# Kernel optimization log

Hardware: AMD Instinct MI355X
Metric: run time of the kernel (lower is better)

Reference implementation:

```python
"""One inference step of a hybrid diffusion / flow-matching backbone (DEPTH layers, shared weights).

Each layer: adaLN modulation (shift/scale/gate from SiLU(cond) @ w_mod), sandwich RMSNorm, a
parallel-branch token mixer (A: GQA with per-head q/k RMSNorm and 2-D axial rotary; B: bidirectional
multi-scale retention, chunkwise-recurrent; C: multi-head latent attention with low-rank KV and a
decoupled 2-D rotary key) fed by ONE combined input projection, branch outputs projected to D_MODEL,
merged by per-channel sigmoid gates, then one output projection; then a squared-ReLU MLP.
Context tokens are an un-noised prefix through the same weights: modulated by c_ctx, they read only
context; latent tokens read latent + all context keys in one softmax, and retention scans over latent
start from the final context states of the same direction.

Inputs:
  x_prompt (BATCH, SEQ, D_MODEL)             context tokens of new requests (group i)
  x_sample (DEC_BATCH, DEC_SEQ, D_MODEL)     noisy latent tokens, 64-wide grid (group ii)
  c        (DEC_BATCH, D_MODEL)              conditioning vectors of group ii
  cache_attn_k / cache_attn_v (DEC_BATCH, DEPTH, PAST_LEN, A_KV_HEADS, HEAD_DIM)
  state_ret_fwd / state_ret_bwd (DEC_BATCH, DEPTH, B_HEADS, B_QK_DIM, B_V_DIM)
  cache_mla_ckv   (DEC_BATCH, DEPTH, PAST_LEN, C_KV_RANK)
  cache_mla_krope (DEC_BATCH, DEPTH, PAST_LEN, C_ROPE_DIM)
  c_ctx (D_MODEL,) learned context modulation vector; then per-layer weights stacked on a DEPTH axis.
Output tuple:
  (y_prompt (BATCH, SEQ, D_MODEL), y_sample (DEC_BATCH, DEC_SEQ, D_MODEL),
   new_attn_k (BATCH, DEPTH, SEQ, A_KV_HEADS, HEAD_DIM), new_attn_v (same),
   new_ret_fwd (BATCH, DEPTH, B_HEADS, B_QK_DIM, B_V_DIM), new_ret_bwd (same),
   new_mla_ckv (BATCH, DEPTH, SEQ, C_KV_RANK), new_mla_krope (BATCH, DEPTH, SEQ, C_ROPE_DIM))
"""
import jax, jax.numpy as jnp
from jax import lax

D_MODEL = 2048
BATCH = 16
SEQ = 256
DEPTH = 4
DEC_BATCH = 2
DEC_SEQ = 4096
PAST_LEN = 512

GRID_W = 64
HEAD_DIM = 128
ROPE_THETA = 10000.0
EPS = 1e-6
Q_BLOCK = 128
A_HEADS = 8
A_KV_HEADS = 2
B_HEADS = 4
B_QK_DIM = 128
B_V_DIM = 256
B_CHUNK = 128
C_HEADS = 8
C_Q_RANK = 512
C_KV_RANK = 256
C_NOPE_DIM = 128
C_ROPE_DIM = 64
C_V_DIM = 128
D_FF = 4 * D_MODEL
N_BRANCH = 3
A_Q_W = A_HEADS * HEAD_DIM
A_KV_W = A_KV_HEADS * HEAD_DIM
B_QK_W = B_HEADS * B_QK_DIM
B_V_W = B_HEADS * B_V_DIM
GATE_W = N_BRANCH * D_MODEL
IN_WIDTH = A_Q_W + 2 * A_KV_W + 2 * B_QK_W + 2 * B_V_W + C_Q_RANK + C_KV_RANK + C_ROPE_DIM + GATE_W


def rms_norm(x, g):
    xf = x.astype(jnp.float32)
    y = xf * lax.rsqrt(jnp.mean(xf * xf, axis=-1, keepdims=True) + EPS)
    return (y * g.astype(jnp.float32)).astype(x.dtype)


def grid_positions(n_tokens):
    rows = n_tokens // GRID_W
    row = jnp.repeat(jnp.arange(rows, dtype=jnp.int32), GRID_W)
    col = jnp.tile(jnp.arange(GRID_W, dtype=jnp.int32), rows)
    return row, col


def rope_1d(x, pos):
    half = x.shape[-1] // 2
    inv = ROPE_THETA ** (-jnp.arange(half, dtype=jnp.float32) / half)
    ang = pos.astype(jnp.float32)[:, None] * inv[None, :]
    cos = jnp.cos(ang)[None, :, None, :]
    sin = jnp.sin(ang)[None, :, None, :]
    x1 = x[..., :half].astype(jnp.float32)
    x2 = x[..., half:].astype(jnp.float32)
    return jnp.concatenate([x1 * cos - x2 * sin, x2 * cos + x1 * sin], axis=-1).astype(x.dtype)


def rope_2d(x, row, col):
    h = x.shape[-1] // 2
    return jnp.concatenate([rope_1d(x[..., :h], row), rope_1d(x[..., h:], col)], axis=-1)


def block_attention(q, k, v, scale):
    b, nq, hq, dq = q.shape
    g = k.shape[2]
    rep = hq // g
    nblk = nq // Q_BLOCK
    qb = q.reshape(b, nblk, Q_BLOCK, g, rep, dq).transpose(1, 0, 2, 3, 4, 5)

    def one_block(qblk):
        s = jnp.einsum('bqgrd,bkgd->bgrqk', qblk, k, preferred_element_type=jnp.float32) * scale
        p = jax.nn.softmax(s, axis=-1).astype(v.dtype)
        return jnp.einsum('bgrqk,bkge->bqgre', p, v)

    o = lax.map(one_block, qb)
    return o.transpose(1, 0, 2, 3, 4, 5).reshape(b, nq, hq, v.shape[-1])


def retention_scan(q, k, v, log_gamma, s0):
    b, n, h, dk = q.shape
    dv = v.shape[-1]
    nc = n // B_CHUNK
    qc = q.reshape(b, nc, B_CHUNK, h, dk).astype(jnp.float32)
    kc = k.reshape(b, nc, B_CHUNK, h, dk).astype(jnp.float32) * (dk ** -0.5)
    vc = v.reshape(b, nc, B_CHUNK, h, dv).astype(jnp.float32)
    lg = log_gamma.astype(jnp.float32)
    idx = jnp.arange(B_CHUNK, dtype=jnp.float32)
    diff = idx[:, None] - idx[None, :]
    decay_in = jnp.where(diff[None] >= 0, jnp.exp(jnp.maximum(diff, 0.0)[None] * lg[:, None, None]), 0.0)
    q_decay = jnp.exp((idx + 1.0)[None, :] * lg[:, None])
    k_decay = jnp.exp((B_CHUNK - 1.0 - idx)[None, :] * lg[:, None])
    chunk_decay = jnp.exp(B_CHUNK * lg)
    scores = jnp.einsum('bnihd,bnjhd->bnhij', qc, kc) * decay_in
    o_inner = jnp.einsum('bnhij,bnjhe->bnihe', scores, vc)
    kv = jnp.einsum('bnjhd,hj,bnjhe->bnhde', kc, k_decay, vc)

    def step(s, kv_n):
        return chunk_decay[None, :, None, None] * s + kv_n, s

    s_final, s_prev = lax.scan(step, s0.astype(jnp.float32), jnp.moveaxis(kv, 1, 0))
    s_prev = jnp.moveaxis(s_prev, 0, 1)
    o_cross = jnp.einsum('bnihd,bnhde->bnihe', qc, s_prev) * q_decay.T[None, None, :, :, None]
    o = (o_inner + o_cross).reshape(b, n, h, dv).astype(v.dtype)
    return o, s_final


def bidir_retention(q, k, v, lg_f, lg_b, s0_f, s0_b):
    o_f, s_f = retention_scan(q, k, v, lg_f, s0_f)
    o_b, s_b = retention_scan(q[:, ::-1], k[:, ::-1], v[:, ::-1], lg_b, s0_b)
    return o_f + o_b[:, ::-1], s_f, s_b


def mixer(h, p, pos, ctx):
    b, n, _ = h.shape
    widths = [A_Q_W, A_KV_W, A_KV_W, B_QK_W, B_QK_W, B_V_W, B_V_W, C_Q_RANK, C_KV_RANK, C_ROPE_DIM]
    offsets = []
    acc = 0
    for w in widths:
        acc += w
        offsets.append(acc)
    proj = h @ p['w_in']
    a_q, a_k, a_v, b_q, b_k, b_v, b_g, c_ql, c_kvl, c_kr, gates = jnp.split(proj, offsets, axis=-1)

    a_q = rms_norm(a_q.reshape(b, n, A_HEADS, HEAD_DIM), p['attn_q_norm'])
    a_k = rms_norm(a_k.reshape(b, n, A_KV_HEADS, HEAD_DIM), p['attn_k_norm'])
    a_v = a_v.reshape(b, n, A_KV_HEADS, HEAD_DIM)
    b_q = b_q.reshape(b, n, B_HEADS, B_QK_DIM)
    b_k = b_k.reshape(b, n, B_HEADS, B_QK_DIM)
    b_v = b_v.reshape(b, n, B_HEADS, B_V_DIM)
    lg_f = jax.nn.log_sigmoid(p['ret_decay_fwd'].astype(jnp.float32))
    lg_b = jax.nn.log_sigmoid(p['ret_decay_bwd'].astype(jnp.float32))
    cq = rms_norm(c_ql, p['mla_q_norm']) @ p['w_mla_uq']
    cq = cq.reshape(b, n, C_HEADS, C_NOPE_DIM + C_ROPE_DIM)
    q_nope, q_rope = cq[..., :C_NOPE_DIM], cq[..., C_NOPE_DIM:]
    ckv = rms_norm(c_kvl, p['mla_kv_norm'])
    krope = c_kr

    if pos is None:
        keys_a, vals_a = a_k, a_v
        s0_f = jnp.zeros((b, B_HEADS, B_QK_DIM, B_V_DIM), jnp.float32)
        s0_b = s0_f
        ckv_all, krope_all = ckv, krope
    else:
        row, col = pos
        ctx_k, ctx_v, s0_f, s0_b, ctx_ckv, ctx_krope = ctx
        a_q = rope_2d(a_q, row, col)
        keys_a = jnp.concatenate([rope_2d(a_k, row, col), ctx_k.astype(a_k.dtype)], axis=1)
        vals_a = jnp.concatenate([a_v, ctx_v.astype(a_v.dtype)], axis=1)
        b_q = rope_2d(b_q, row, col)
        b_k = rope_2d(b_k, row, col)
        q_rope = rope_2d(q_rope, row, col)
        krope_lat = rope_2d(krope[:, :, None, :], row, col)[:, :, 0, :]
        ckv_all = jnp.concatenate([ckv, ctx_ckv.astype(ckv.dtype)], axis=1)
        krope_all = jnp.concatenate([krope_lat, ctx_krope.astype(krope.dtype)], axis=1)

    o_a = block_attention(a_q, keys_a, vals_a, HEAD_DIM ** -0.5).reshape(b, n, A_Q_W)

    o_b, s_f, s_b = bidir_retention(b_q, b_k, b_v, lg_f, lg_b, s0_f, s0_b)
    o_b = rms_norm(o_b, p['ret_gn'].reshape(B_HEADS, B_V_DIM)).reshape(b, n, B_V_W)
    o_b = jax.nn.silu(b_g) * o_b

    nk = ckv_all.shape[1]
    kv_up = (ckv_all @ p['w_mla_ukv']).reshape(b, nk, C_HEADS, C_NOPE_DIM + C_V_DIM)
    k_nope, v_c = kv_up[..., :C_NOPE_DIM], kv_up[..., C_NOPE_DIM:]
    k_c = jnp.concatenate([k_nope, jnp.broadcast_to(krope_all[:, :, None, :], (b, nk, C_HEADS, C_ROPE_DIM))], axis=-1)
    q_c = jnp.concatenate([q_nope, q_rope], axis=-1)
    o_c = block_attention(q_c, k_c, v_c, (C_NOPE_DIM + C_ROPE_DIM) ** -0.5).reshape(b, n, C_HEADS * C_V_DIM)

    g = jax.nn.sigmoid(gates.reshape(b, n, N_BRANCH, D_MODEL))
    merged = (g[:, :, 0] * (o_a @ p['w_branch_a'])
              + g[:, :, 1] * (o_b @ p['w_branch_b'])
              + g[:, :, 2] * (o_c @ p['w_branch_c']))
    out = merged @ p['w_out']
    if pos is None:
        return out, (a_k, a_v, s_f, s_b, ckv, krope)
    return out, None


def layer(x, mod, p, pos, ctx):
    shift1, scale1, gate1, shift2, scale2, gate2 = jnp.split(mod[:, None, :].astype(x.dtype), 6, axis=-1)
    h = rms_norm(x, p['g_pre_mix']) * (1.0 + scale1) + shift1
    m, new_ctx = mixer(h, p, pos, ctx)
    x = x + gate1 * rms_norm(m, p['g_post_mix'])
    h = rms_norm(x, p['g_pre_mlp']) * (1.0 + scale2) + shift2
    f = jnp.square(jax.nn.relu(h @ p['w_mlp_up'])) @ p['w_mlp_down']
    x = x + gate2 * rms_norm(f, p['g_post_mlp'])
    return x, new_ctx


def _normal(k, shape, scale):
    return jax.random.normal(k, shape, jnp.float32) * scale


def setup_inputs(seed: int = 0) -> dict:
    key = jax.random.key(seed)
    ks = jax.random.split(key, 40)
    D = D_MODEL
    base_decay = jnp.log(2.0 ** (5.0 + jnp.arange(B_HEADS, dtype=jnp.float32)) - 1.0)
    return {
        'x_prompt': _normal(ks[0], (BATCH, SEQ, D), 1.0),
        'x_sample': _normal(ks[1], (DEC_BATCH, DEC_SEQ, D), 1.0),
        'c': _normal(ks[2], (DEC_BATCH, D), 1.0),
        'cache_attn_k': _normal(ks[3], (DEC_BATCH, DEPTH, PAST_LEN, A_KV_HEADS, HEAD_DIM), 1.0),
        'cache_attn_v': _normal(ks[4], (DEC_BATCH, DEPTH, PAST_LEN, A_KV_HEADS, HEAD_DIM), 1.0),
        'state_ret_fwd': _normal(ks[5], (DEC_BATCH, DEPTH, B_HEADS, B_QK_DIM, B_V_DIM), 0.3),
        'state_ret_bwd': _normal(ks[6], (DEC_BATCH, DEPTH, B_HEADS, B_QK_DIM, B_V_DIM), 0.3),
        'cache_mla_ckv': _normal(ks[7], (DEC_BATCH, DEPTH, PAST_LEN, C_KV_RANK), 1.0),
        'cache_mla_krope': _normal(ks[8], (DEC_BATCH, DEPTH, PAST_LEN, C_ROPE_DIM), 1.0),
        'c_ctx': _normal(ks[9], (D,), 1.0),
        'w_mod': _normal(ks[10], (DEPTH, D, 6 * D), 0.5 * D ** -0.5),
        'b_mod': _normal(ks[11], (DEPTH, 6 * D), 0.02),
        'g_pre_mix': 1.0 + _normal(ks[12], (DEPTH, D), 0.02),
        'g_post_mix': 1.0 + _normal(ks[13], (DEPTH, D), 0.02),
        'g_pre_mlp': 1.0 + _normal(ks[14], (DEPTH, D), 0.02),
        'g_post_mlp': 1.0 + _normal(ks[15], (DEPTH, D), 0.02),
        'w_in': _normal(ks[16], (DEPTH, D, IN_WIDTH), D ** -0.5),
        'attn_q_norm': 1.0 + _normal(ks[17], (DEPTH, HEAD_DIM), 0.02),
        'attn_k_norm': 1.0 + _normal(ks[18], (DEPTH, HEAD_DIM), 0.02),
        'ret_decay_fwd': base_decay[None, :] + _normal(ks[19], (DEPTH, B_HEADS), 0.1),
        'ret_decay_bwd': base_decay[None, :] + _normal(ks[20], (DEPTH, B_HEADS), 0.1),
        'ret_gn': 1.0 + _normal(ks[21], (DEPTH, B_V_W), 0.02),
        'mla_q_norm': 1.0 + _normal(ks[22], (DEPTH, C_Q_RANK), 0.02),
        'mla_kv_norm': 1.0 + _normal(ks[23], (DEPTH, C_KV_RANK), 0.02),
        'w_mla_uq': _normal(ks[24], (DEPTH, C_Q_RANK, C_HEADS * (C_NOPE_DIM + C_ROPE_DIM)), C_Q_RANK ** -0.5),
        'w_mla_ukv': _normal(ks[25], (DEPTH, C_KV_RANK, C_HEADS * (C_NOPE_DIM + C_V_DIM)), C_KV_RANK ** -0.5),
        'w_branch_a': _normal(ks[26], (DEPTH, A_Q_W, D), A_Q_W ** -0.5),
        'w_branch_b': _normal(ks[27], (DEPTH, B_V_W, D), B_V_W ** -0.5),
        'w_branch_c': _normal(ks[28], (DEPTH, C_HEADS * C_V_DIM, D), (C_HEADS * C_V_DIM) ** -0.5),
        'w_out': _normal(ks[29], (DEPTH, D, D), D ** -0.5),
        'w_mlp_up': _normal(ks[30], (DEPTH, D, D_FF), D ** -0.5),
        'w_mlp_down': _normal(ks[31], (DEPTH, D_FF, D), D_FF ** -0.5),
    }


def reference(x_prompt, x_sample, c, cache_attn_k, cache_attn_v, state_ret_fwd, state_ret_bwd,
              cache_mla_ckv, cache_mla_krope, c_ctx, w_mod, b_mod, g_pre_mix, g_post_mix,
              g_pre_mlp, g_post_mlp, w_in, attn_q_norm, attn_k_norm, ret_decay_fwd, ret_decay_bwd,
              ret_gn, mla_q_norm, mla_kv_norm, w_mla_uq, w_mla_ukv, w_branch_a, w_branch_b,
              w_branch_c, w_out, w_mlp_up, w_mlp_down):
    row, col = grid_positions(x_sample.shape[1])
    y_p = x_prompt
    y_s = x_sample
    ak_l, av_l, sf_l, sb_l, ckv_l, kr_l = [], [], [], [], [], []
    for l in range(DEPTH):
        p = {
            'g_pre_mix': g_pre_mix[l], 'g_post_mix': g_post_mix[l],
            'g_pre_mlp': g_pre_mlp[l], 'g_post_mlp': g_post_mlp[l],
            'w_in': w_in[l], 'attn_q_norm': attn_q_norm[l], 'attn_k_norm': attn_k_norm[l],
            'ret_decay_fwd': ret_decay_fwd[l], 'ret_decay_bwd': ret_decay_bwd[l], 'ret_gn': ret_gn[l],
            'mla_q_norm': mla_q_norm[l], 'mla_kv_norm': mla_kv_norm[l],
            'w_mla_uq': w_mla_uq[l], 'w_mla_ukv': w_mla_ukv[l],
            'w_branch_a': w_branch_a[l], 'w_branch_b': w_branch_b[l], 'w_branch_c': w_branch_c[l],
            'w_out': w_out[l], 'w_mlp_up': w_mlp_up[l], 'w_mlp_down': w_mlp_down[l],
        }
        mod_ctx = (jax.nn.silu(c_ctx) @ w_mod[l] + b_mod[l])[None, :]
        y_p, (ak, av, sf, sb, ckv, kr) = layer(y_p, mod_ctx, p, None, None)
        ak_l.append(ak); av_l.append(av); sf_l.append(sf); sb_l.append(sb); ckv_l.append(ckv); kr_l.append(kr)
        mod_lat = jax.nn.silu(c) @ w_mod[l] + b_mod[l]
        ctx = (cache_attn_k[:, l], cache_attn_v[:, l], state_ret_fwd[:, l], state_ret_bwd[:, l],
               cache_mla_ckv[:, l], cache_mla_krope[:, l])
        y_s, _ = layer(y_s, mod_lat, p, (row, col), ctx)
    new_attn_k = jnp.stack(ak_l, axis=1)
    new_attn_v = jnp.stack(av_l, axis=1)
    new_ret_fwd = jnp.stack(sf_l, axis=1)
    new_ret_bwd = jnp.stack(sb_l, axis=1)
    new_mla_ckv = jnp.stack(ckv_l, axis=1)
    new_mla_krope = jnp.stack(kr_l, axis=1)
    return (y_p, y_s, new_attn_k, new_attn_v, new_ret_fwd, new_ret_bwd, new_mla_ckv, new_mla_krope)
```

## Files before the change

kernel.hip:

```cpp
#include <hip/hip_runtime.h>
#include <cstdio>
#include <cstdint>

#define LAS __attribute__((address_space(3)))
#define GAS __attribute__((address_space(1)))
typedef unsigned short bf16_t;
typedef short bf16x8 __attribute__((ext_vector_type(8)));
typedef short s16x4 __attribute__((ext_vector_type(4)));
typedef float f32x4 __attribute__((ext_vector_type(4)));
typedef float f32x2 __attribute__((ext_vector_type(2)));
typedef float f32x16 __attribute__((ext_vector_type(16)));
typedef unsigned u32x4 __attribute__((ext_vector_type(4)));
typedef unsigned u32x2 __attribute__((ext_vector_type(2)));

constexpr int DM = 2048, NCTX = 4096, NLAT = 8192, NTOK = 12288, DEPTH = 4, DFF = 8192;
constexpr int NPROJ = 11776;
constexpr int PADE = 64;
constexpr int LDP = NPROJ + PADE, LDH = DM + PADE, LDU = DFF + PADE, LDO = 1024 + PADE, LDCQ = 1536 + PADE, LDKV = 2048 + PADE;
constexpr int C_AQ = 0, C_AK = 1024, C_AV = 1280, C_BQ = 1536, C_BK = 2048, C_BV = 2560, C_BG = 3584, C_CQL = 4608, C_CKV = 5120, C_CKR = 5376, C_GATE = 5632;
constexpr int NALL = 13312;
constexpr int KVL = 4608;
constexpr float EPS = 1e-6f;
constexpr int NWAVES = 8, NTHR = 512;

constexpr size_t WS_CTL = 0, CTL_BYTES = 1u << 20;
constexpr size_t WS_MOD = CTL_BYTES;
constexpr size_t WS_WIN = 2u << 20;
constexpr size_t SZ_WIN = (size_t)NPROJ * LDH * 2;
constexpr size_t WS_WUQ = WS_WIN + 4 * SZ_WIN;
constexpr size_t SZ_WUQ = (size_t)1536 * 512 * 2;
constexpr size_t WS_WUKV = WS_WUQ + 4 * SZ_WUQ;
constexpr size_t SZ_WUKV = (size_t)2048 * 256 * 2;
constexpr size_t WS_WBR = WS_WUKV + 4 * SZ_WUKV;
constexpr size_t SZ_WBR1 = (size_t)2048 * LDO * 2;
constexpr size_t WS_WOUT = WS_WBR + 12 * SZ_WBR1;
constexpr size_t SZ_WOUT = (size_t)2048 * LDH * 2;
constexpr size_t WS_WUP = WS_WOUT + 4 * SZ_WOUT;
constexpr size_t SZ_WUP = (size_t)8192 * LDH * 2, SZ_WDN = (size_t)2048 * LDU * 2;
constexpr size_t WS_WDN = WS_WUP + 4 * SZ_WUP;
constexpr size_t WS_H = WS_WDN + 4 * SZ_WDN;
constexpr size_t WS_PROJ = WS_H + (size_t)NTOK * LDH * 2;
constexpr size_t WS_KA = WS_PROJ + (size_t)NTOK * LDP * 2;
constexpr size_t WS_VA = WS_KA + (size_t)NALL * 256 * 2;
constexpr size_t WS_CKV = WS_VA + (size_t)NALL * 256 * 2;
constexpr size_t WS_KROPE = WS_CKV + (size_t)NALL * 256 * 2;
constexpr size_t WS_CQ = WS_KROPE + (size_t)NALL * 64 * 2;
constexpr size_t WS_KVUP = WS_CQ + (size_t)NTOK * LDCQ * 2;
constexpr size_t WS_OABC = WS_KVUP + (size_t)NALL * LDKV * 2;
constexpr size_t SZ_O1 = (size_t)NTOK * LDO * 2;
constexpr size_t WS_MERGED = WS_OABC + 3 * SZ_O1;
constexpr size_t WS_PART = WS_MERGED + (size_t)NTOK * LDH * 2;
constexpr size_t SZ_PART1 = (size_t)NTOK * DM * 4;
constexpr size_t WS_END = WS_PART + 2 * SZ_PART1;
constexpr size_t RET_ST = 32768;
constexpr size_t WS_RKV = WS_PART;
constexpr size_t WS_RS = WS_PART + (size_t)96 * 4 * 2 * RET_ST * 4;
static_assert(WS_RS + (size_t)96 * 4 * 2 * RET_ST * 2 <= WS_END, "ws map");

constexpr int LDS_BYTES = 147456;
constexpr int LDSCTL_OFF = 131072;
constexpr int LDS_RS_OFF = 131072 + 1024;
constexpr int LDS_WSCR_OFF = 131072 + 2048;

__device__ __forceinline__ unsigned cvt_pk_bf16(float lo, float hi) { unsigned r; asm volatile("v_cvt_pk_bf16_f32 %0, %1, %2" : "=v"(r) : "v"(lo), "v"(hi)); return r; }
__device__ __forceinline__ float bf_lo(unsigned u) { return __uint_as_float(u << 16); }
__device__ __forceinline__ float bf_hi(unsigned u) { return __uint_as_float(u & 0xffff0000u); }
template <int X> __device__ __forceinline__ float swz_xor(float v) { return __int_as_float(__builtin_amdgcn_ds_swizzle(__float_as_int(v), 0x1f | (X << 10))); }
__device__ __forceinline__ float wave_sum(float v) {
    v += swz_xor<1>(v); v += swz_xor<2>(v); v += swz_xor<4>(v); v += swz_xor<8>(v); v += swz_xor<16>(v);
    auto rr = __builtin_amdgcn_permlane32_swap(__float_as_uint(v), __float_as_uint(v), false, false);
    return __uint_as_float(rr[0]) + __uint_as_float(rr[1]);
}
__device__ __forceinline__ float fast_exp(float x) { return __builtin_amdgcn_exp2f(x * 1.4426950408889634f); }
__device__ __forceinline__ float sigmoidf_(float x) { return __builtin_amdgcn_rcpf(1.0f + fast_exp(-x)); }
__device__ __forceinline__ float siluf_(float x) { return x * sigmoidf_(x); }
#define LDS_WAIT() asm volatile("s_waitcnt lgkmcnt(0)" ::: "memory")
#define VM_WAIT() asm volatile("s_waitcnt vmcnt(0)" ::: "memory")

#define XB_TMO      128
#define XB_XCNT(j)  (256  + 64 * (j))
#define XB_XSUB(j)  (1280 + 64 * (j))
#define XB_XGEN(j)  (2304 + 64 * (j))
#define XB_TOP      3328
#define XB_TOPGEN   3392
#define XCD_BAR_WORDS 3456
#define XB_SPIN_CAP (1u << 22)
__device__ __forceinline__ unsigned xb_ld(unsigned* p)              { return __hip_atomic_load(p, __ATOMIC_RELAXED, __HIP_MEMORY_SCOPE_AGENT); }
__device__ __forceinline__ unsigned xb_add(unsigned* p, unsigned v) { return __hip_atomic_fetch_add(p, v, __ATOMIC_RELAXED, __HIP_MEMORY_SCOPE_AGENT); }
__device__ __forceinline__ unsigned xb_xcc_id() { return (unsigned)__builtin_amdgcn_s_getreg((3 << 11) | 20) & 0xFu; }
#define XB_SPIN(cond, bar) do { unsigned _sp = 0; while (cond) { __builtin_amdgcn_s_sleep(1); \
    if ((++_sp & 255u) == 0u) { if (xb_ld(&(bar)[XB_TMO])) break; if (_sp > XB_SPIN_CAP) { atomicAdd(&(bar)[XB_TMO], 1u); break; } } } } while (0)
struct XcdBarrier { unsigned* bar; unsigned x; volatile LAS unsigned* st; };
__device__ __forceinline__ XcdBarrier xcd_barrier_post(unsigned* bar, volatile LAS unsigned* st) {
    XcdBarrier b; b.bar = bar; b.x = xb_xcc_id(); b.st = st;
    if (threadIdx.x == 0) (void)xb_add(&bar[XB_XCNT(b.x)], 1u);
    return b;
}
__device__ __forceinline__ void xcd_barrier_complete(unsigned* bar, unsigned x, unsigned& nloc, unsigned& nx) {
    const unsigned G = gridDim.x * gridDim.y * gridDim.z;
    unsigned sum, cnt, mine, sp = 0u;
    for (;;) {
        sum = 0u; cnt = 0u; mine = 0u;
#pragma unroll
        for (unsigned j = 0; j < 16; ++j) { const unsigned c = xb_ld(&bar[XB_XCNT(j)]); sum += c; cnt += (c > 0u) ? 1u : 0u; mine = (j == x) ? c : mine; }
        if (sum == G) break;
        __builtin_amdgcn_s_sleep(1);
        if ((++sp & 255u) == 0u) { if (xb_ld(&bar[XB_TMO])) break; if (sp > XB_SPIN_CAP) { atomicAdd(&bar[XB_TMO], 1u); break; } }
    }
    nloc = mine > 0u ? mine : 1u; nx = cnt > 0u ? cnt : 1u;
}
__device__ __forceinline__ void xcd_barrier(const XcdBarrier& b, const bool leader) {
    asm volatile("s_waitcnt vmcnt(0)" ::: "memory");
    __syncthreads();
    if (leader) {
        unsigned* bar = b.bar;
        __builtin_amdgcn_s_waitcnt(0);
        unsigned nloc = b.st[0], nx = b.st[1];
        if (nloc == 0u) { xcd_barrier_complete(bar, b.x, nloc, nx); b.st[0] = nloc; b.st[1] = nx; }
        const unsigned old = xb_add(&bar[XB_XSUB(b.x)], 1u);
        const unsigned gen = old / nloc;
        if (old + 1u == (gen + 1u) * nloc) {
            __builtin_amdgcn_fence(__ATOMIC_RELEASE, "agent");
            asm volatile("s_waitcnt vmcnt(0)" ::: "memory");
            const unsigned og = xb_add(&bar[XB_TOP], 1u);
            const unsigned tg = og / nx;
            if (og + 1u == (tg + 1u) * nx) xb_add(&bar[XB_TOPGEN], 1u);
            else XB_SPIN(xb_ld(&bar[XB_TOPGEN]) == tg, bar);
            __builtin_amdgcn_fence(__ATOMIC_ACQUIRE, "agent");
            xb_add(&bar[XB_XGEN(b.x)], 1u);
            asm volatile("s_waitcnt vmcnt(0)" ::: "memory");
        } else {
            XB_SPIN(xb_ld(&bar[XB_XGEN(b.x)]) == gen, bar);
            __builtin_amdgcn_fence(__ATOMIC_ACQUIRE, "agent");
            asm volatile("s_waitcnt vmcnt(0)" ::: "memory");
        }
    }
    __syncthreads();
}

namespace pg8 {
constexpr int BM = 256, BK = 64, HALF = 128, HTB = HALF * BK * 2, STAGE_BYTES = 8 * HTB, NXCD = 8, WGM = 8;
__host__ __device__ __forceinline__ int lds_byte(int r, int c) { const int st = (r >> 4) * 2 + (c >> 5), rr = r & 15, cc = c & 31, ob = rr * 64 + cc * 2; return st * 1024 + (ob ^ (((ob >> 9) & 1) << 5)); }
__host__ __device__ __forceinline__ void stage_rc(int b, int& R, int& C) { const int st = b / 1024, sb = b % 1024, swz = sb ^ (((sb >> 9) & 1) << 5); R = (st >> 1) * 16 + swz / 64; C = (st & 1) * 32 + (swz % 64) / 2; }
__host__ __device__ __forceinline__ int perm32(int rho) { const int n = rho >> 4, i = rho & 15; return 8 * (i >> 2) + 4 * n + (i & 3); }

struct Unit { int pm, pn, z; };
template <int M, int N, int NZ, bool ZINNER>
__device__ __forceinline__ bool next_unit(int k, int G, int c, Unit& u) {
    constexpr int nM = M / BM, nN = N / BM, nNx = ZINNER ? nN : nN * NZ, nwg = nM * nNx;
    int i, z;
    if (ZINNER) { i = k / NZ; z = k - i * NZ; } else { i = k; z = 0; }
    const int L = i * G + c; if (L >= nwg) return false;
    int wgid = L; { constexpr int q = nwg / NXCD, r = nwg % NXCD; const int xcd = wgid % NXCD, off = wgid / NXCD; wgid = (xcd < r ? xcd * (q + 1) : r * (q + 1) + (xcd - r) * q) + off; }
    constexpr int nig = WGM * nNx; const int gid = wgid / nig, fm = gid * WGM, gsz = (nM - fm) < WGM ? (nM - fm) : WGM;
    u.pm = fm + ((wgid % nig) % gsz); const int pnx = (wgid % nig) / gsz;
    if (ZINNER) { u.pn = pnx; u.z = z; } else { u.z = pnx / nN; u.pn = pnx - u.z * nN; }
    return true;
}

template <int ACT  > struct EpiBf16 {
    static constexpr bool PERM = true;
    bf16_t* O; int ldc; size_t zstride;
    __device__ __forceinline__ void operator()(const f32x4 (&acc)[2][2][4][2], const Unit& u, int wr, int wc, int fr, int fq) const {
        const int row0 = u.pm * BM + wr * 64 + fr; const int col0 = u.pn * BM + wc * 32 + 8 * fq; bf16_t* Oz = O + (size_t)u.z * zstride;
#pragma unroll
        for (int ai = 0; ai < 2; ++ai)
#pragma unroll
            for (int m = 0; m < 4; ++m) { bf16_t* rowp = Oz + (size_t)(row0 + ai * HALF + m * 16) * ldc + col0;
#pragma unroll
                for (int bj = 0; bj < 2; ++bj) { f32x4 v0 = acc[ai][bj][m][0], v1 = acc[ai][bj][m][1];
                    if (ACT == 1) {
#pragma unroll
                        for (int j = 0; j < 4; ++j) { const float a = fmaxf(v0[j], 0.f), b = fmaxf(v1[j], 0.f); v0[j] = a * a; v1[j] = b * b; } }
                    u32x4 w; w.x = cvt_pk_bf16(v0[0], v0[1]); w.y = cvt_pk_bf16(v0[2], v0[3]); w.z = cvt_pk_bf16(v1[0], v1[1]); w.w = cvt_pk_bf16(v1[2], v1[3]);
                    *(u32x4*)(rowp + bj * HALF) = w; } }
    }
};
struct EpiF32Z {
    static constexpr bool PERM = false;
    float* C; int ldc; size_t zstride;
    __device__ __forceinline__ void operator()(const f32x4 (&acc)[2][2][4][2], const Unit& u, int wr, int wc, int fr, int fq) const {
        const int row0 = u.pm * BM + wr * 64 + fr, col0 = u.pn * BM + wc * 32 + 4 * fq; float* Cz = C + (size_t)u.z * zstride;
#pragma unroll
        for (int ai = 0; ai < 2; ++ai)
#pragma unroll
            for (int m = 0; m < 4; ++m) { float* rowp = Cz + (size_t)(row0 + ai * HALF + m * 16) * ldc + col0;
#pragma unroll
                for (int bj = 0; bj < 2; ++bj)
#pragma unroll
                    for (int n = 0; n < 2; ++n) *(f32x4*)(rowp + bj * HALF + n * 16) = acc[ai][bj][m][n]; }
    }
};
struct EpiBranch {
    static constexpr bool PERM = true;
    const bf16_t* gates; int ldg;
    bf16_t* scr; bf16_t* O;
    __device__ __forceinline__ void operator()(const f32x4 (&acc)[2][2][4][2], const Unit& u, int wr, int wc, int fr, int fq) const {
        const int row0 = u.pm * BM + wr * 64 + fr; const int col0 = u.pn * BM + wc * 32 + 8 * fq;
#pragma unroll
        for (int ai = 0; ai < 2; ++ai)
#pragma unroll
            for (int mp = 0; mp < 2; ++mp) {
                u32x4 g[2][2], s[2][2];
#pragma unroll
                for (int mm = 0; mm < 2; ++mm)
#pragma unroll
                    for (int bj = 0; bj < 2; ++bj) { const size_t row = (size_t)(row0 + ai * HALF + (mp * 2 + mm) * 16); const int col = col0 + bj * HALF;
                        g[mm][bj] = *(const u32x4*)(gates + row * ldg + (size_t)u.z * 2048 + col);
                        if (u.z != 0) s[mm][bj] = *(const u32x4*)(scr + row * 2048 + col); }
#pragma unroll
                for (int mm = 0; mm < 2; ++mm)
#pragma unroll
                    for (int bj = 0; bj < 2; ++bj) { const int m = mp * 2 + mm; const size_t row = (size_t)(row0 + ai * HALF + m * 16); const int col = col0 + bj * HALF;
                        const u32x4 gg = g[mm][bj]; f32x4 v0 = acc[ai][bj][m][0], v1 = acc[ai][bj][m][1];
                        v0[0] *= sigmoidf_(bf_lo(gg.x)); v0[1] *= sigmoidf_(bf_hi(gg.x)); v0[2] *= sigmoidf_(bf_lo(gg.y)); v0[3] *= sigmoidf_(bf_hi(gg.y));
                        v1[0] *= sigmoidf_(bf_lo(gg.z)); v1[1] *= sigmoidf_(bf_hi(gg.z)); v1[2] *= sigmoidf_(bf_lo(gg.w)); v1[3] *= sigmoidf_(bf_hi(gg.w));
                        if (u.z != 0) { const u32x4 ss = s[mm][bj]; v0[0] += bf_lo(ss.x); v0[1] += bf_hi(ss.x); v0[2] += bf_lo(ss.y); v0[3] += bf_hi(ss.y);
                            v1[0] += bf_lo(ss.z); v1[1] += bf_hi(ss.z); v1[2] += bf_lo(ss.w); v1[3] += bf_hi(ss.w); }
                        u32x4 w; w.x = cvt_pk_bf16(v0[0], v0[1]); w.y = cvt_pk_bf16(v0[2], v0[3]); w.z = cvt_pk_bf16(v1[0], v1[1]); w.w = cvt_pk_bf16(v1[2], v1[3]);
                        if (u.z != 2) *(u32x4*)(scr + row * 2048 + col) = w; else *(u32x4*)(O + row * LDH + col) = w; }
            }
    }
};

template <class Epi, int M, int N, int LDA, int LDB, int KU, int NZ, bool ZINNER, size_t AZS, size_t BZS, bool ALIGN_EPI = true>
__device__ __forceinline__ void gemm_phase(LAS unsigned char* lds, const int tid, const void* Aptr, const void* Bptr, int G, int c, const Epi& E) {
    const char* const Abase = (const char*)Aptr; const char* const Bbase = (const char*)Bptr;
    const int wid = __builtin_amdgcn_readfirstlane(tid >> 6), lane = tid & 63, wr = wid >> 2, wc = wid & 3, fr = lane & 15, fq = lane >> 4;
    constexpr int nt = KU / BK;
    unsigned voffA[2], voffB[2];
#pragma unroll
    for (int i = 0; i < 2; ++i) { int R, C; stage_rc(tid * 16 + i * 8192, R, C); const int Rb = Epi::PERM ? ((R & ~31) + perm32(R & 31)) : R;
        voffA[i] = (unsigned)(R * LDA + C) * 2u; voffB[i] = (unsigned)(Rb * LDB + C) * 2u; }
    constexpr size_t kstep = (size_t)(BK * 2);
    constexpr size_t hstepA = (size_t)HALF * LDA * 2, hstepB = (size_t)HALF * LDB * 2;
    constexpr size_t tstepA = 2 * hstepA, tstepB = 2 * hstepB;
    const unsigned ldsw = (unsigned)wid * 1024u;
    const int aoff = lds_byte(wr * 64 + fr, fq * 8), boff = lds_byte(wc * 32 + fr, fq * 8);
#define PG8_SA(b, h) (((b) * 2 + (h)) * HTB)
#define PG8_SB(b, h) ((4 + (b) * 2 + (h)) * HTB)
#define PG8_STAGE(bufoff, gbase, voff) do { _Pragma("unroll") for (int _i = 0; _i < 2; ++_i) \
        __builtin_amdgcn_global_load_lds((const unsigned*)((const char*)(gbase) + (voff)[_i]), (LAS unsigned*)(lds + (bufoff) + ldsw + _i * 8192), 16, 0, 0); } while (0)
#define PG8_LDA(dst, b, h) do { _Pragma("unroll") for (int m = 0; m < 4; ++m) _Pragma("unroll") for (int k = 0; k < 2; ++k) dst[m][k] = *(const LAS bf16x8*)(lds + PG8_SA(b, h) + aoff + m * 2048 + k * 1024); } while (0)
#define PG8_LDB(dst, b, h) do { _Pragma("unroll") for (int n = 0; n < 2; ++n) _Pragma("unroll") for (int k = 0; k < 2; ++k) dst[n][k] = *(const LAS bf16x8*)(lds + PG8_SB(b, h) + boff + n * 2048 + k * 1024); } while (0)
#define PG8_MMA(ai, bj, At, Bt) do { __builtin_amdgcn_s_setprio(1); _Pragma("unroll") for (int m = 0; m < 4; ++m) _Pragma("unroll") for (int n = 0; n < 2; ++n) _Pragma("unroll") for (int k = 0; k < 2; ++k) \
        acc[ai][bj][m][n] = __builtin_amdgcn_mfma_f32_16x16x32_bf16(Bt[n][k], At[m][k], acc[ai][bj][m][n], 0, 0, 0); __builtin_amdgcn_s_setprio(0); } while (0)
#define PG8_WAIT_V(n) asm volatile("s_waitcnt vmcnt(" #n ")" ::: "memory")
#define PG8_WAIT_L(n) asm volatile("s_waitcnt lgkmcnt(" #n ")" ::: "memory")
#define PG8_BAR __builtin_amdgcn_s_barrier()
#define PG8_SCHED __builtin_amdgcn_sched_barrier(0)
    Unit cur, nxt; int ui = 0;
    if (!next_unit<M, N, NZ, ZINNER>(0, G, c, cur)) return;
    f32x4 acc[2][2][4][2];
#pragma unroll
    for (int a = 0; a < 2; ++a)
#pragma unroll
        for (int b = 0; b < 2; ++b)
#pragma unroll
            for (int m = 0; m < 4; ++m)
#pragma unroll
                for (int n = 0; n < 2; ++n) acc[a][b][m][n] = (f32x4){0.f, 0.f, 0.f, 0.f};
    bf16x8 At[4][2], B0[2][2], B1[2][2];
    const char* cA = Abase + (size_t)cur.z * AZS + (size_t)cur.pm * tstepA; const char* cB = Bbase + (size_t)cur.z * BZS + (size_t)cur.pn * tstepB;
    PG8_STAGE(PG8_SB(0, 0), cB, voffB); PG8_STAGE(PG8_SB(0, 1), cB + hstepB, voffB); PG8_STAGE(PG8_SA(0, 0), cA, voffA); PG8_STAGE(PG8_SA(0, 1), cA + hstepA, voffA);
    if (wr == 1) PG8_BAR;
    PG8_WAIT_V(2); PG8_BAR;
    PG8_STAGE(PG8_SB(1, 0), cB + kstep, voffB); PG8_STAGE(PG8_SA(1, 0), cA + kstep, voffA); PG8_STAGE(PG8_SB(1, 1), cB + hstepB + kstep, voffB);
    PG8_WAIT_V(6); PG8_BAR;
    for (;;) {
        const bool has_next = next_unit<M, N, NZ, ZINNER>(ui + 1, G, c, nxt);
        const char* nA = has_next ? Abase + (size_t)nxt.z * AZS + (size_t)nxt.pm * tstepA : cA; const char* nB = has_next ? Bbase + (size_t)nxt.z * BZS + (size_t)nxt.pn * tstepB : cB;
#pragma nounroll
        for (int t = 0; t < nt; t += 2) {
            const bool last = (t == nt - 2);
            const char* a1 = cA + (size_t)(t + 1) * kstep;
            const char* a2 = last ? nA : cA + (size_t)(t + 2) * kstep; const char* b2 = last ? nB : cB + (size_t)(t + 2) * kstep;
            const char* a3 = a2 + kstep; const char* b3 = b2 + kstep;
            PG8_LDB(B0, 0, 0); PG8_LDB(B1, 0, 1); PG8_SCHED; PG8_LDA(At, 0, 0); PG8_STAGE(PG8_SA(1, 1), a1 + hstepA, voffA);
            PG8_WAIT_V(8); PG8_WAIT_L(0); PG8_BAR; PG8_MMA(0, 0, At, B0); PG8_MMA(0, 1, At, B1); PG8_BAR; PG8_SCHED;
            PG8_LDA(At, 0, 1); PG8_STAGE(PG8_SB(0, 0), b2, voffB); PG8_STAGE(PG8_SB(0, 1), b2 + hstepB, voffB); PG8_STAGE(PG8_SA(0, 0), a2, voffA);
            PG8_WAIT_V(8); PG8_WAIT_L(0); PG8_BAR; PG8_MMA(1, 0, At, B0); PG8_MMA(1, 1, At, B1); PG8_BAR; PG8_SCHED;
            PG8_LDB(B0, 1, 0); PG8_LDB(B1, 1, 1); PG8_SCHED; PG8_LDA(At, 1, 0); PG8_STAGE(PG8_SA(0, 1), a2 + hstepA, voffA);
            PG8_WAIT_V(8); PG8_WAIT_L(0); PG8_BAR; PG8_MMA(0, 0, At, B0); PG8_MMA(0, 1, At, B1); PG8_BAR; PG8_SCHED;
            PG8_LDA(At, 1, 1); PG8_STAGE(PG8_SB(1, 0), b3, voffB); PG8_STAGE(PG8_SB(1, 1), b3 + hstepB, voffB); PG8_STAGE(PG8_SA(1, 0), a3, voffA);
            PG8_WAIT_V(8); PG8_WAIT_L(0); PG8_BAR; PG8_MMA(1, 0, At, B0); PG8_MMA(1, 1, At, B1); PG8_BAR; PG8_SCHED;
        }
        if constexpr (ALIGN_EPI) { if (wr == 0) PG8_BAR; }
        E(acc, cur, wr, wc, fr, fq);
        if (!has_next) break;
#pragma unroll
        for (int a = 0; a < 2; ++a)
#pragma unroll
            for (int b = 0; b < 2; ++b)
#pragma unroll
                for (int m = 0; m < 4; ++m)
#pragma unroll
                    for (int n = 0; n < 2; ++n) acc[a][b][m][n] = (f32x4){0.f, 0.f, 0.f, 0.f};
        cur = nxt; cA = nA; cB = nB; ++ui;
        if constexpr (ALIGN_EPI) { if (wr == 1) PG8_BAR; }
    }
    PG8_WAIT_V(0);
    if constexpr (!ALIGN_EPI) { if (wr == 0) PG8_BAR; }
    PG8_BAR;
#undef PG8_SA
#undef PG8_SB
#undef PG8_STAGE
#undef PG8_LDA
#undef PG8_LDB
#undef PG8_MMA
#undef PG8_WAIT_V
#undef PG8_WAIT_L
#undef PG8_BAR
#undef PG8_SCHED
}
}

namespace att {
constexpr int NW = 8, QBLK = 32, KVBLK = 64;
constexpr int SHM_T = KVBLK * 128 * 2;
#define KSWZ(row, colB) ((row) * 256 + ((colB) ^ (((row) & 7) << 4)))
#define SBAR() __builtin_amdgcn_sched_barrier(0)
__device__ __forceinline__ int crow(int r, int hi) { return (r & 3) + 8 * (r >> 2) + 4 * hi; }
__device__ __forceinline__ int v_st(int k, int c) { const int kk = (k & ~0xC) | ((k & 4) << 1) | ((k & 8) >> 1); return ((kk >> 3) * 4 + (c >> 5)) * 512 + ((kk & 7) * 32 + (c & 31)) * 2; }
__device__ __forceinline__ int v_rd_base(int lane) { return ((lane & 3) << 3) | (((lane >> 2) & 3) << 6) | (((lane >> 4) & 1) << 5) | (((lane >> 5) & 1) << 8); }
constexpr int v_rd_off(int d0, int ks, int half) { return d0 * 512 + ks * 4096 + half * 2048; }
template <int OFF> __device__ __forceinline__ s16x4 tr_read(int vb) {
    s16x4 r; asm volatile("ds_read_b64_tr_b16 %0, %1 offset:%2" : "=&v"(r) : "v"(vb), "i"(OFF) : "memory"); return r;
}
#define PKLH(L, H) (bf16x8){L[0], L[1], L[2], L[3], H[0], H[1], H[2], H[3]}
template <int D0> __device__ __forceinline__ void pv_one(f32x16& od, int vb, bf16x8 pa0, bf16x8 pa1, bf16x8 pa2, bf16x8 pa3) {
    const s16x4 l0 = tr_read<v_rd_off(D0, 0, 0)>(vb), h0 = tr_read<v_rd_off(D0, 0, 1)>(vb), l1 = tr_read<v_rd_off(D0, 1, 0)>(vb), h1 = tr_read<v_rd_off(D0, 1, 1)>(vb);
    const s16x4 l2 = tr_read<v_rd_off(D0, 2, 0)>(vb), h2 = tr_read<v_rd_off(D0, 2, 1)>(vb), l3 = tr_read<v_rd_off(D0, 3, 0)>(vb), h3 = tr_read<v_rd_off(D0, 3, 1)>(vb);
    asm volatile("s_waitcnt lgkmcnt(0)" ::: "memory"); SBAR();
    od = __builtin_amdgcn_mfma_f32_32x32x16_bf16(pa0, PKLH(l0, h0), od, 0, 0, 0);
    od = __builtin_amdgcn_mfma_f32_32x32x16_bf16(pa1, PKLH(l1, h1), od, 0, 0, 0);
    od = __builtin_amdgcn_mfma_f32_32x32x16_bf16(pa2, PKLH(l2, h2), od, 0, 0, 0);
    od = __builtin_amdgcn_mfma_f32_32x32x16_bf16(pa3, PKLH(l3, h3), od, 0, 0, 0);
}
__device__ __forceinline__ void pv_d0(f32x16* o, int vb, bf16x8 pa0, bf16x8 pa1, bf16x8 pa2, bf16x8 pa3) {
    pv_one<0>(o[0], vb, pa0, pa1, pa2, pa3); pv_one<1>(o[1], vb, pa0, pa1, pa2, pa3); pv_one<2>(o[2], vb, pa0, pa1, pa2, pa3); pv_one<3>(o[3], vb, pa0, pa1, pa2, pa3);
}
__device__ __forceinline__ void p_to_frags(const f32x16& p0, const f32x16& p1, bf16x8& pa0, bf16x8& pa1, bf16x8& pa2, bf16x8& pa3) {
#define PK4(P, BASE, OUT) do { unsigned a0 = cvt_pk_bf16(P[BASE + 0], P[BASE + 1]), a1 = cvt_pk_bf16(P[BASE + 2], P[BASE + 3]);   \
    unsigned b0 = cvt_pk_bf16(P[BASE + 4], P[BASE + 5]), b1 = cvt_pk_bf16(P[BASE + 6], P[BASE + 7]);                              \
    auto r0 = __builtin_amdgcn_permlane32_swap(a0, b0, false, false); auto r1 = __builtin_amdgcn_permlane32_swap(a1, b1, false, false); \
    u32x4 w = {r0[0], r1[0], r0[1], r1[1]}; OUT = *reinterpret_cast<bf16x8*>(&w); } while (0)
    PK4(p0, 0, pa0); PK4(p0, 8, pa1); PK4(p1, 0, pa2); PK4(p1, 8, pa3);
#undef PK4
}
template <int DQK> struct Cfg { static constexpr float SCALE = DQK == 128 ? 0.088388347648318440f : 0.072168783648703220f; static constexpr float THR = 8.f; };
template <int DQK>
__device__ __forceinline__ void partialSM(f32x16& p0, f32x16& p1, float& m_reg, float& mn, float& alpha) {
    constexpr float SCALE = Cfg<DQK>::SCALE, THR = Cfg<DQK>::THR;
    constexpr float C = SCALE * 1.4426950408889634f;
    float pmax = p0[0];
#pragma unroll
    for (int r = 1; r < 16; ++r) pmax = fmaxf(pmax, p0[r]);
#pragma unroll
    for (int r = 0; r < 16; ++r) pmax = fmaxf(pmax, p1[r]);
    { auto rr = __builtin_amdgcn_permlane32_swap(__float_as_uint(pmax), __float_as_uint(pmax), false, false);
      pmax = fmaxf(__uint_as_float(rr[0]), __uint_as_float(rr[1])); }
    if (__builtin_expect(__all(pmax - m_reg <= THR / SCALE), 1)) { mn = m_reg; alpha = 1.f; }
    else { mn = fmaxf(m_reg, pmax); alpha = __builtin_amdgcn_exp2f((m_reg - mn) * C); m_reg = mn; }
    float mnC = -mn * C;
#pragma unroll
    for (int r = 0; r < 16; ++r) p0[r] = fmaf(p0[r], C, mnC);
#pragma unroll
    for (int r = 0; r < 16; ++r) p1[r] = fmaf(p1[r], C, mnC);
#pragma unroll
    for (int r = 0; r < 16; ++r) p0[r] = __builtin_amdgcn_exp2f(p0[r]);
}
__device__ __forceinline__ void finishSM(f32x16& p0, f32x16& p1, float alpha, float& l_reg, bf16x8& pa0, bf16x8& pa1, bf16x8& pa2, bf16x8& pa3) {
#pragma unroll
    for (int r = 0; r < 16; ++r) p1[r] = __builtin_amdgcn_exp2f(p1[r]);
    float ps = 0;
#pragma unroll
    for (int r = 0; r < 16; ++r) ps += p0[r];
#pragma unroll
    for (int r = 0; r < 16; ++r) ps += p1[r];
    { auto rr = __builtin_amdgcn_permlane32_swap(__float_as_uint(ps), __float_as_uint(ps), false, false);
      ps = __uint_as_float(rr[0]) + __uint_as_float(rr[1]); }
    l_reg = l_reg * alpha + ps;
    p_to_frags(p0, p1, pa0, pa1, pa2, pa3);
}
template <int DQK>
__device__ __forceinline__ void qkt(f32x16& p0, f32x16& p1, const LAS char* Ks, const LAS char* Rs, const bf16x8* qr, int r32, int hi) {
    p0 = f32x16{}; p1 = f32x16{};
#pragma unroll
    for (int d0 = 0; d0 < 8; ++d0) { const int cb = (d0 * 16 + hi * 8) * 2;
        const bf16x8 b0 = *reinterpret_cast<const LAS bf16x8*>(Ks + KSWZ(r32, cb));
        const bf16x8 b1 = *reinterpret_cast<const LAS bf16x8*>(Ks + KSWZ(32 + r32, cb));
        p0 = __builtin_amdgcn_mfma_f32_32x32x16_bf16(b0, qr[d0], p0, 0, 0, 0);
        p1 = __builtin_amdgcn_mfma_f32_32x32x16_bf16(b1, qr[d0], p1, 0, 0, 0); }
    if constexpr (DQK == 192) {
#pragma unroll
        for (int d0 = 0; d0 < 4; ++d0) { const int cb = (d0 * 16 + hi * 8) * 2;
            const bf16x8 b0 = *reinterpret_cast<const LAS bf16x8*>(Rs + KSWZ(r32, cb));
            const bf16x8 b1 = *reinterpret_cast<const LAS bf16x8*>(Rs + KSWZ(32 + r32, cb));
            p0 = __builtin_amdgcn_mfma_f32_32x32x16_bf16(b0, qr[8 + d0], p0, 0, 0, 0);
            p1 = __builtin_amdgcn_mfma_f32_32x32x16_bf16(b1, qr[8 + d0], p1, 0, 0, 0); }
    }
}
template <int DQK> constexpr int attn_lds_bytes() { return 4 * SHM_T + (DQK == 192 ? 2 * SHM_T : 0) + NW * 64 * 4; }

template <int DQK, int LDQ, int LDK, int LDV, int LDO>
__device__ __forceinline__ void attn_body(const bf16_t* __restrict__ Qb, const bf16_t* __restrict__ Kh, const bf16_t* __restrict__ Rh, const bf16_t* __restrict__ Vh,
                                          bf16_t* __restrict__ Ob, int seq, LAS char* lds, const int tid) {
    constexpr int ND = DQK / 16;
    const int wid = tid >> 6, lane = tid & 63, r32 = lane & 31, hi = lane >> 5;
    LAS char* V_lds = lds; LAS char* K_lds = lds + 2 * SHM_T; LAS char* R_lds = lds + 4 * SHM_T;
    LAS float* wsl = (LAS float*)(lds + 4 * SHM_T + (DQK == 192 ? 2 * SHM_T : 0)) + wid * 64; LAS float* li_l = wsl; LAS float* al_l = wsl + 32;
    float m_reg = -1e30f, l_reg = 0; f32x16 o[4] = {}; bf16x8 qr[ND];
    const bf16_t* Qw = Qb + (long)(wid * QBLK + r32) * LDQ + hi * 8;
#pragma unroll
    for (int d0 = 0; d0 < ND; ++d0) qr[d0] = *reinterpret_cast<const bf16x8*>(Qw + d0 * 16);
    const int sr = tid >> 4, sc = (tid & 15) * 8, vst0 = v_st(sr, sc), vst1 = v_st(32 + sr, sc);
    const int rr = tid >> 3, rc = (tid & 7) * 8;
    const int vb0 = (int)(uintptr_t)V_lds + v_rd_base(lane);
    struct { bf16x8 vs0, vs1, ks0, ks1, rs; } sr_[2];
#define SLOAD(i, k0) do { sr_[i].vs0 = *reinterpret_cast<const bf16x8*>(&Vh[(long)((k0) + sr) * LDV + sc]); sr_[i].vs1 = *reinterpret_cast<const bf16x8*>(&Vh[(long)((k0) + 32 + sr) * LDV + sc]); \
    sr_[i].ks0 = *reinterpret_cast<const bf16x8*>(&Kh[(long)((k0) + sr) * LDK + sc]); sr_[i].ks1 = *reinterpret_cast<const bf16x8*>(&Kh[(long)((k0) + 32 + sr) * LDK + sc]); \
    if constexpr (DQK == 192) sr_[i].rs = *reinterpret_cast<const bf16x8*>(&Rh[(long)((k0) + rr) * 64 + rc]); } while (0)
#define SWRITE(b, i) do { *(LAS bf16x8*)(V_lds + (b) * SHM_T + vst0) = sr_[i].vs0; *(LAS bf16x8*)(V_lds + (b) * SHM_T + vst1) = sr_[i].vs1; const int kc = sc * 2; \
    *(LAS bf16x8*)(K_lds + (b) * SHM_T + KSWZ(sr, kc)) = sr_[i].ks0; *(LAS bf16x8*)(K_lds + (b) * SHM_T + KSWZ(32 + sr, kc)) = sr_[i].ks1; \
    if constexpr (DQK == 192) *(LAS bf16x8*)(R_lds + (b) * SHM_T + KSWZ(rr, rc * 2)) = sr_[i].rs; } while (0)
#define SWAIT() do { if constexpr (DQK == 192) asm volatile("s_waitcnt vmcnt(5)" ::: "memory"); else asm volatile("s_waitcnt vmcnt(4)" ::: "memory"); } while (0)
#define RESC(a) do { if (__any((a) < 1.f)) { if (hi == 0) al_l[r32] = (a); asm volatile("s_waitcnt lgkmcnt(0)" ::: "memory"); \
    _Pragma("unroll") for (int d = 0; d < 4; ++d) _Pragma("unroll") for (int r = 0; r < 16; ++r) o[d][r] *= al_l[crow(r, hi)]; } } while (0)
    f32x16 pA0, pA1, pB0, pB1; float mnA, mnB, alA, alB; bf16x8 pa0, pa1, pa2, pa3; const int NT = seq / KVBLK;
    constexpr int SE = 0, SO = 1;
    SLOAD(SE, 0); asm volatile("s_waitcnt vmcnt(0)" ::: "memory"); SWRITE(0, SE); __syncthreads();
    qkt<DQK>(pA0, pA1, K_lds, R_lds, qr, r32, hi); partialSM<DQK>(pA0, pA1, m_reg, mnA, alA);
    SLOAD(SO, KVBLK); if (2 < NT) SLOAD(SE, 2 * KVBLK);
    SWAIT(); SWRITE(1, SO); __syncthreads();
    for (int j = 1; j + 1 < NT; j += 2) {
        SBAR(); qkt<DQK>(pB0, pB1, K_lds + SHM_T, R_lds + SHM_T, qr, r32, hi);
        finishSM(pA0, pA1, alA, l_reg, pa0, pa1, pa2, pa3); SBAR();
        SLOAD(SO, (j + 2) * KVBLK); SBAR();
        pv_d0(o, vb0, pa0, pa1, pa2, pa3); partialSM<DQK>(pB0, pB1, m_reg, mnB, alB);
        __syncthreads(); SWAIT(); SWRITE(0, SE);
        RESC(alB); __syncthreads();
        SBAR(); qkt<DQK>(pA0, pA1, K_lds, R_lds, qr, r32, hi);
        finishSM(pB0, pB1, alB, l_reg, pa0, pa1, pa2, pa3); SBAR();
        if (j + 3 < NT) SLOAD(SE, (j + 3) * KVBLK); SBAR();
        pv_d0(o, vb0 + SHM_T, pa0, pa1, pa2, pa3); partialSM<DQK>(pA0, pA1, m_reg, mnA, alA);
        __syncthreads(); SWAIT(); SWRITE(1, SO);
        RESC(alA); __syncthreads();
    }
    SBAR(); qkt<DQK>(pB0, pB1, K_lds + SHM_T, R_lds + SHM_T, qr, r32, hi);
    finishSM(pA0, pA1, alA, l_reg, pa0, pa1, pa2, pa3); SBAR();
    pv_d0(o, vb0, pa0, pa1, pa2, pa3); partialSM<DQK>(pB0, pB1, m_reg, mnB, alB);
    __syncthreads(); RESC(alB);
    finishSM(pB0, pB1, alB, l_reg, pa0, pa1, pa2, pa3); SBAR();
    pv_d0(o, vb0 + SHM_T, pa0, pa1, pa2, pa3);
    if (hi == 0) li_l[r32] = l_reg; asm volatile("s_waitcnt lgkmcnt(0)" ::: "memory");
    float rli[16];
#pragma unroll
    for (int r = 0; r < 16; ++r) rli[r] = __builtin_amdgcn_rcpf(li_l[crow(r, hi)]);
    bf16_t* Ow = Ob + (long)(wid * QBLK) * LDO;
#pragma unroll
    for (int r = 0; r < 16; ++r) { const int orow = crow(r, hi);
#pragma unroll
        for (int d0 = 0; d0 < 4; ++d0) Ow[(long)orow * LDO + d0 * 32 + r32] = (bf16_t)(cvt_pk_bf16(o[d0][r] * rli[r], 0.f) & 0xffffu); }
    __syncthreads();
#undef SLOAD
#undef SWRITE
#undef SWAIT
#undef RESC
}
template <int DQK, int LDQ, int LDK, int LDV, int LDO>
__device__ __forceinline__ void attn_simple(const bf16_t* __restrict__ Qb, const bf16_t* __restrict__ Kh, const bf16_t* __restrict__ Rh, const bf16_t* __restrict__ Vh,
                                            bf16_t* __restrict__ Ob, int seq, LAS char* lds, const int tid) {
    constexpr int ND = DQK / 16;
    const int wid = tid >> 6, lane = tid & 63, r32 = lane & 31, hi = lane >> 5;
    LAS char* V_lds = lds; LAS char* K_lds = lds + 2 * SHM_T; LAS char* R_lds = lds + 4 * SHM_T;
    LAS float* wsl = (LAS float*)(lds + 4 * SHM_T + (DQK == 192 ? 2 * SHM_T : 0)) + wid * 64; LAS float* li_l = wsl; LAS float* al_l = wsl + 32;
    float m_reg = -1e30f, l_reg = 0; f32x16 o[4] = {}; bf16x8 qr[ND];
    const bf16_t* Qw = Qb + (long)(wid * QBLK + r32) * LDQ + hi * 8;
#pragma unroll
    for (int d0 = 0; d0 < ND; ++d0) qr[d0] = *reinterpret_cast<const bf16x8*>(Qw + d0 * 16);
    const int sr = tid >> 4, sc = (tid & 15) * 8, vst0 = v_st(sr, sc), vst1 = v_st(32 + sr, sc);
    const int rr = tid >> 3, rc = (tid & 7) * 8;
    const int vb0 = (int)(uintptr_t)V_lds + v_rd_base(lane);
    bf16x8 vs0, vs1, ks0, ks1, rs;
#define SLOAD(k0) do { vs0 = *reinterpret_cast<const bf16x8*>(&Vh[(long)((k0) + sr) * LDV + sc]); vs1 = *reinterpret_cast<const bf16x8*>(&Vh[(long)((k0) + 32 + sr) * LDV + sc]); \
    ks0 = *reinterpret_cast<const bf16x8*>(&Kh[(long)((k0) + sr) * LDK + sc]); ks1 = *reinterpret_cast<const bf16x8*>(&Kh[(long)((k0) + 32 + sr) * LDK + sc]); \
    if constexpr (DQK == 192) rs = *reinterpret_cast<const bf16x8*>(&Rh[(long)((k0) + rr) * 64 + rc]); } while (0)
#define SWRITE(b) do { *(LAS bf16x8*)(V_lds + (b) * SHM_T + vst0) = vs0; *(LAS bf16x8*)(V_lds + (b) * SHM_T + vst1) = vs1; const int kc = sc * 2; \
    *(LAS bf16x8*)(K_lds + (b) * SHM_T + KSWZ(sr, kc)) = ks0; *(LAS bf16x8*)(K_lds + (b) * SHM_T + KSWZ(32 + sr, kc)) = ks1; \
    if constexpr (DQK == 192) *(LAS bf16x8*)(R_lds + (b) * SHM_T + KSWZ(rr, rc * 2)) = rs; } while (0)
    const int NT = seq / KVBLK;
    SLOAD(0); asm volatile("s_waitcnt vmcnt(0)" ::: "memory"); SWRITE(0); __syncthreads();
    if (1 < NT) SLOAD(KVBLK);
    for (int j = 0; j < NT; ++j) {
        const int b = j & 1;
        f32x16 p0, p1; float mn, alpha; bf16x8 pa0, pa1, pa2, pa3;
        qkt<DQK>(p0, p1, K_lds + b * SHM_T, R_lds + b * SHM_T, qr, r32, hi);
        partialSM<DQK>(p0, p1, m_reg, mn, alpha);
        if (__any(alpha < 1.f)) { if (hi == 0) al_l[r32] = alpha; asm volatile("s_waitcnt lgkmcnt(0)" ::: "memory");
#pragma unroll
            for (int d = 0; d < 4; ++d)
#pragma unroll
                for (int r = 0; r < 16; ++r) o[d][r] *= al_l[crow(r, hi)]; }
        finishSM(p0, p1, alpha, l_reg, pa0, pa1, pa2, pa3);
        if (j + 1 < NT) SWRITE(b ^ 1);
        if (j + 2 < NT) SLOAD((j + 2) * KVBLK);
        pv_d0(o, vb0 + b * SHM_T, pa0, pa1, pa2, pa3);
        __syncthreads();
    }
    if (hi == 0) li_l[r32] = l_reg; asm volatile("s_waitcnt lgkmcnt(0)" ::: "memory");
    float rli[16];
#pragma unroll
    for (int r = 0; r < 16; ++r) rli[r] = __builtin_amdgcn_rcpf(li_l[crow(r, hi)]);
    bf16_t* Ow = Ob + (long)(wid * QBLK) * LDO;
#pragma unroll
    for (int r = 0; r < 16; ++r) { const int orow = crow(r, hi);
#pragma unroll
        for (int d0 = 0; d0 < 4; ++d0) Ow[(long)orow * LDO + d0 * 32 + r32] = (bf16_t)(cvt_pk_bf16(o[d0][r] * rli[r], 0.f) & 0xffffu); }
    __syncthreads();
#undef SLOAD
#undef SWRITE
}
#define RSWZ(row, colB) ((row) * 128 + ((colB) ^ ((((row) >> 1) & 7) << 4)))
template <int DQK>
__device__ __forceinline__ void qkt_dma(f32x16& p0, f32x16& p1, const LAS char* Ks, const LAS char* Rs, const bf16x8* qr, int r32, int hi) {
    p0 = f32x16{}; p1 = f32x16{};
#pragma unroll
    for (int d0 = 0; d0 < 8; ++d0) { const int cb = (d0 * 16 + hi * 8) * 2;
        const bf16x8 b0 = *reinterpret_cast<const LAS bf16x8*>(Ks + KSWZ(r32, cb));
        const bf16x8 b1 = *reinterpret_cast<const LAS bf16x8*>(Ks + KSWZ(32 + r32, cb));
        p0 = __builtin_amdgcn_mfma_f32_32x32x16_bf16(b0, qr[d0], p0, 0, 0, 0);
        p1 = __builtin_amdgcn_mfma_f32_32x32x16_bf16(b1, qr[d0], p1, 0, 0, 0); }
    if constexpr (DQK == 192) {
#pragma unroll
        for (int d0 = 0; d0 < 4; ++d0) { const int cb = (d0 * 16 + hi * 8) * 2;
            const bf16x8 b0 = *reinterpret_cast<const LAS bf16x8*>(Rs + RSWZ(r32, cb));
            const bf16x8 b1 = *reinterpret_cast<const LAS bf16x8*>(Rs + RSWZ(32 + r32, cb));
            p0 = __builtin_amdgcn_mfma_f32_32x32x16_bf16(b0, qr[8 + d0], p0, 0, 0, 0);
            p1 = __builtin_amdgcn_mfma_f32_32x32x16_bf16(b1, qr[8 + d0], p1, 0, 0, 0); }
    }
}
template <int DQK, int LDQ, int LDK, int LDV, int LDO>
__device__ __forceinline__ void attn_dma(const bf16_t* __restrict__ Qb, const bf16_t* __restrict__ Kh, const bf16_t* __restrict__ Rh, const bf16_t* __restrict__ Vh,
                                         bf16_t* __restrict__ Ob, int seq, LAS char* lds, LAS float* wscr, const int tid) {
    constexpr int ND = DQK / 16, KOFF = 0, VOFF = 3 * SHM_T, ROFF = 6 * SHM_T;
    const int wid = __builtin_amdgcn_readfirstlane(tid >> 6), lane = tid & 63, r32 = lane & 31, hi = lane >> 5;
    LAS float* li_l = wscr + wid * 64; LAS float* al_l = li_l + 32;
    float m_reg = -1e30f, l_reg = 0; f32x16 o[4] = {}; bf16x8 qr[ND];
    const bf16_t* Qw = Qb + (long)(wid * QBLK + r32) * LDQ + hi * 8;
#pragma unroll
    for (int d0 = 0; d0 < ND; ++d0) qr[d0] = *reinterpret_cast<const bf16x8*>(Qw + d0 * 16);
    unsigned voK[2], voV[2], voR;
#pragma unroll
    for (int i = 0; i < 2; ++i) { const int B = i * 8192 + wid * 1024 + lane * 16;
        { const int row = B >> 8, colB = (B & 255) ^ ((row & 7) << 4); voK[i] = (unsigned)(row * LDK * 2 + colB); }
        { const int sub = B >> 9, kk = (sub >> 2) * 8 + ((B & 511) >> 6), c = (sub & 3) * 32 + ((B & 63) >> 1); const int k = (kk & ~0xC) | ((kk & 4) << 1) | ((kk & 8) >> 1);
          voV[i] = (unsigned)((k * LDV + c) * 2); } }
    { const int B = wid * 1024 + lane * 16, row = B >> 7, colB = (B & 127) ^ (((row >> 1) & 7) << 4); voR = (unsigned)(row * 128 + colB); }
    const int vb0 = (int)(uintptr_t)lds + VOFF + v_rd_base(lane);
    const int NT = seq / KVBLK;
#define GLDS(gp, lp) __builtin_amdgcn_global_load_lds((const unsigned*)(gp), (LAS unsigned*)(lp), 16, 0, 0)
#define ISSUE(t, b) do { const char* kg_ = (const char*)Kh + (size_t)(t) * (KVBLK * LDK * 2); const char* vg_ = (const char*)Vh + (size_t)(t) * (KVBLK * LDV * 2); \
    LAS char* kl_ = lds + KOFF + (b) * SHM_T + wid * 1024; LAS char* vl_ = lds + VOFF + (b) * SHM_T + wid * 1024; \
    GLDS(kg_ + voK[0], kl_); GLDS(kg_ + voK[1], kl_ + 8192); GLDS(vg_ + voV[0], vl_); GLDS(vg_ + voV[1], vl_ + 8192); \
    if constexpr (DQK == 192) GLDS((const char*)Rh + (size_t)(t) * (KVBLK * 128) + voR, lds + ROFF + (b) * 8192 + wid * 1024); } while (0)
#define WAITV(n) asm volatile("s_waitcnt vmcnt(" #n ")" ::: "memory")
#define BARX() do { asm volatile("s_waitcnt lgkmcnt(0)" ::: "memory"); __builtin_amdgcn_s_barrier(); asm volatile("" ::: "memory"); SBAR(); } while (0)
#define RESC(a) do { if (__any((a) < 1.f)) { if (hi == 0) al_l[r32] = (a); asm volatile("s_waitcnt lgkmcnt(0)" ::: "memory"); \
    _Pragma("unroll") for (int d = 0; d < 4; ++d) _Pragma("unroll") for (int r = 0; r < 16; ++r) o[d][r] *= al_l[crow(r, hi)]; } } while (0)
    f32x16 pA0, pA1, pB0, pB1; float mnA, mnB, alA, alB; bf16x8 pa0, pa1, pa2, pa3;
    ISSUE(0, 0); ISSUE(1, 1); if (2 < NT) ISSUE(2, 2);
    if (2 < NT) { if constexpr (DQK == 192) WAITV(10); else WAITV(8); } else { if constexpr (DQK == 192) WAITV(5); else WAITV(4); }
    BARX();
    qkt_dma<DQK>(pA0, pA1, lds + KOFF, lds + ROFF, qr, r32, hi); partialSM<DQK>(pA0, pA1, m_reg, mnA, alA);
    if (2 < NT) { if constexpr (DQK == 192) WAITV(5); else WAITV(4); } else WAITV(0);
    BARX();
    int bp = 0, bc = 1;
#define STEP(j, C0, C1, mnC, alC, P0, P1, alP) do { \
    SBAR(); qkt_dma<DQK>(C0, C1, lds + KOFF + bc * SHM_T, lds + ROFF + bc * 8192, qr, r32, hi); \
    finishSM(P0, P1, alP, l_reg, pa0, pa1, pa2, pa3); SBAR(); \
    pv_d0(o, vb0 + bp * SHM_T, pa0, pa1, pa2, pa3); partialSM<DQK>(C0, C1, m_reg, mnC, alC); \
    WAITV(0); BARX(); \
    if ((j) + 2 < NT) ISSUE((j) + 2, bp); \
    RESC(alC); \
    bp = bc; bc = (bc == 2) ? 0 : bc + 1; } while (0)
    for (int j = 1; j + 1 < NT; j += 2) {
        STEP(j, pB0, pB1, mnB, alB, pA0, pA1, alA);
        STEP(j + 1, pA0, pA1, mnA, alA, pB0, pB1, alB);
    }
    STEP(NT - 1, pB0, pB1, mnB, alB, pA0, pA1, alA);
    finishSM(pB0, pB1, alB, l_reg, pa0, pa1, pa2, pa3); SBAR();
    pv_d0(o, vb0 + bp * SHM_T, pa0, pa1, pa2, pa3);
    if (hi == 0) li_l[r32] = l_reg; asm volatile("s_waitcnt lgkmcnt(0)" ::: "memory");
    float rli[16];
#pragma unroll
    for (int r = 0; r < 16; ++r) rli[r] = __builtin_amdgcn_rcpf(li_l[crow(r, hi)]);
    bf16_t* Ow = Ob + (long)(wid * QBLK) * LDO;
#pragma unroll
    for (int r = 0; r < 16; ++r) { const int orow = crow(r, hi);
#pragma unroll
        for (int d0 = 0; d0 < 4; ++d0) Ow[(long)orow * LDO + d0 * 32 + r32] = (bf16_t)(cvt_pk_bf16(o[d0][r] * rli[r], 0.f) & 0xffffu); }
    BARX();
#undef GLDS
#undef ISSUE
#undef WAITV
#undef BARX
#undef RESC
#undef STEP
}
}

struct Params {
    const float* in[32];
    float* out; unsigned char* ws;
    int ph_lo, ph_hi;
};
enum { I_XP = 0, I_XS, I_C, I_CAK, I_CAV, I_SRF, I_SRB, I_CCKV, I_CKR, I_CCTX, I_WMOD, I_BMOD, I_GPMIX, I_GPOMIX, I_GPMLP, I_GPOMLP, I_WIN, I_AQN, I_AKN, I_RDF, I_RDB, I_RGN,
       I_MQN, I_MKVN, I_WUQ, I_WUKV, I_WBA, I_WBB, I_WBC, I_WOUT, I_WUP, I_WDN };
constexpr size_t O_YP = 0, O_YS = 8388608, O_NAK = 25165824, O_NAV = O_NAK + 4194304, O_NRF = O_NAV + 4194304, O_NRB = O_NRF + 8388608, O_NCKV = O_NRB + 8388608, O_NKR = O_NCKV + 4194304, O_END = O_NKR + 1048576;

typedef const __attribute__((address_space(4))) Params CParams;
struct Ctx {
    LAS unsigned char* lds; int tid, lane, wave, bid, G;
    CParams* p;
};

struct TItem { const float* W; bf16_t* WT; int K, N, ldw, shift_from, shift; };
__device__ __forceinline__ void ti_load(f32x4 (&v)[8], const TItem& t, int item, int lane) {
    const int nblk = t.N / 32, kb = item / nblk, nb = item - kb * nblk, k0 = 64 * kb, n0 = 32 * nb;
    const float* p = t.W + (size_t)(k0 + (lane >> 3)) * t.N + n0 + (lane & 7) * 4;
#pragma unroll
    for (int i = 0; i < 8; ++i) v[i] = *(const f32x4*)(p + (size_t)(8 * i) * t.N);
}
__device__ __forceinline__ void ti_store(const f32x4 (&v)[8], const TItem& t, int item, int lane, LAS float* scr) {
    const int nblk = t.N / 32, kb = item / nblk, nb = item - kb * nblk, k0 = 64 * kb, n0 = 32 * nb;
#pragma unroll
    for (int i = 0; i < 8; ++i) { LAS float* s = scr + (8 * i + (lane >> 3)) * 33 + (lane & 7) * 4; s[0] = v[i][0]; s[1] = v[i][1]; s[2] = v[i][2]; s[3] = v[i][3]; }
    LDS_WAIT(); asm volatile("" ::: "memory");
    const int c = lane & 7; const int r0 = n0 + (n0 >= t.shift_from ? t.shift : 0);
#pragma unroll
    for (int j = 0; j < 4; ++j) { const int n = (lane >> 3) + 8 * j; const LAS float* s = scr + (8 * c) * 33 + n;
        u32x4 o; o.x = cvt_pk_bf16(s[0 * 33], s[1 * 33]); o.y = cvt_pk_bf16(s[2 * 33], s[3 * 33]); o.z = cvt_pk_bf16(s[4 * 33], s[5 * 33]); o.w = cvt_pk_bf16(s[6 * 33], s[7 * 33]);
        *(u32x4*)(t.WT + (size_t)(r0 + n) * t.ldw + k0 + 8 * c) = o; }
    LDS_WAIT(); asm volatile("" ::: "memory");
}
__device__ __forceinline__ TItem ti_decode(CParams& P, unsigned char* ws, int l, int& r) {
    constexpr int I_IN = 32 * 362, I_UQ = 8 * 48, I_UKV = 4 * 64, I_BR = 16 * 64, I_OUT = 32 * 64, I_UP = 32 * 256;
    if (r < I_IN) return TItem{P.in[I_WIN] + (size_t)l * 2048 * 11584, (bf16_t*)(ws + WS_WIN + l * SZ_WIN), 2048, 11584, LDH, 5440, 192}; r -= I_IN;
    if (r < I_UQ) return TItem{P.in[I_WUQ] + (size_t)l * 512 * 1536, (bf16_t*)(ws + WS_WUQ + l * SZ_WUQ), 512, 1536, 512, 1 << 30, 0}; r -= I_UQ;
    if (r < I_UKV) return TItem{P.in[I_WUKV] + (size_t)l * 256 * 2048, (bf16_t*)(ws + WS_WUKV + l * SZ_WUKV), 256, 2048, 256, 1 << 30, 0}; r -= I_UKV;
    if (r < 3 * I_BR) { const int z = r / I_BR; r -= z * I_BR; return TItem{P.in[I_WBA + z] + (size_t)l * 1024 * 2048, (bf16_t*)(ws + WS_WBR + (l * 3 + z) * SZ_WBR1), 1024, 2048, LDO, 1 << 30, 0}; } r -= 3 * I_BR;
    if (r < I_OUT) return TItem{P.in[I_WOUT] + (size_t)l * 2048 * 2048, (bf16_t*)(ws + WS_WOUT + l * SZ_WOUT), 2048, 2048, LDH, 1 << 30, 0}; r -= I_OUT;
    if (r < I_UP) return TItem{P.in[I_WUP] + (size_t)l * 2048 * 8192, (bf16_t*)(ws + WS_WUP + l * SZ_WUP), 2048, 8192, LDH, 1 << 30, 0}; r -= I_UP;
    return TItem{P.in[I_WDN] + (size_t)l * 8192 * 2048, (bf16_t*)(ws + WS_WDN + l * SZ_WDN), 8192, 2048, LDU, 1 << 30, 0};
}
__device__ __forceinline__ void convert_layer(const Ctx& F, const int l, const int b0, const int nb) {
    CParams& P = *F.p; unsigned char* ws = P.ws; const int bi = F.bid - b0;
    {
        LAS float* sv = (LAS float*)F.lds;
        LAS float* red = (LAS float*)(F.lds + 32768);
        for (int i = F.tid; i < 3 * 2048; i += NTHR) { const int v = i >> 11, k = i & 2047; const float x = (v == 0) ? P.in[I_CCTX][k] : P.in[I_C][(v - 1) * 2048 + k]; sv[i] = siluf_(x); }
        __syncthreads();
        float* MOD = (float*)(ws + WS_MOD);
        const int c4 = F.tid & 15, kq = F.tid >> 4;
        for (int cg = bi; cg < 192; cg += nb) {
            const float* w = P.in[I_WMOD] + (size_t)l * 2048 * 12288 + cg * 64 + c4 * 4;
            f32x4 a0 = {0, 0, 0, 0}, a1 = a0, a2 = a0;
#pragma unroll 8
            for (int kk = 0; kk < 64; ++kk) { const int k = kq + 32 * kk; const f32x4 wv = *(const f32x4*)(w + (size_t)k * 12288);
                a0 += wv * sv[k]; a1 += wv * sv[2048 + k]; a2 += wv * sv[4096 + k]; }
#pragma unroll
            for (int j = 0; j < 4; ++j) { red[(kq * 3 + 0) * 64 + c4 * 4 + j] = a0[j]; red[(kq * 3 + 1) * 64 + c4 * 4 + j] = a1[j]; red[(kq * 3 + 2) * 64 + c4 * 4 + j] = a2[j]; }
            __syncthreads();
            if (F.tid < 192) { const int v = F.tid >> 6, col = F.tid & 63; float s = 0.f;
#pragma unroll 8
                for (int q = 0; q < 32; ++q) s += red[(q * 3 + v) * 64 + col];
                MOD[((size_t)l * 3 + v) * 12288 + cg * 64 + col] = s + P.in[I_BMOD][(size_t)l * 12288 + cg * 64 + col]; }
            __syncthreads();
        }
    }
    {
        LAS float* scr = (LAS float*)(F.lds + F.wave * 16384);
        const int gw = bi * NWAVES + F.wave, NGW = nb * NWAVES;
        constexpr int PER_L = 32 * 362 + 8 * 48 + 4 * 64 + 3 * 16 * 64 + 32 * 64 + 32 * 256 + 128 * 64;
        f32x4 va[8], vb[8], vc[8];
#define TI_LOAD(buf, itx) do { if ((itx) < PER_L) { int r_ = (itx); const TItem t_ = ti_decode(P, ws, l, r_); ti_load(buf, t_, r_, F.lane); } } while (0)
#define TI_STORE(buf, itx) do { if ((itx) < PER_L) { int r_ = (itx); const TItem t_ = ti_decode(P, ws, l, r_); ti_store(buf, t_, r_, F.lane, scr); } } while (0)
        TI_LOAD(va, gw); TI_LOAD(vb, gw + NGW);
        for (int it = gw; it < PER_L; it += 3 * NGW) {
            TI_LOAD(vc, it + 2 * NGW); TI_STORE(va, it);
            TI_LOAD(va, it + 3 * NGW); TI_STORE(vb, it + NGW);
            TI_LOAD(vb, it + 4 * NGW); TI_STORE(vc, it + 2 * NGW);
        }
#undef TI_LOAD
#undef TI_STORE
    }
}

__device__ __forceinline__ void norm_phase(const Ctx& F, const float* xin_ctx, const float* xin_lat, const bf16_t* o0, const bf16_t* o1, float* X, bf16_t* H,
                                           const float* modA, int gate_off, const float* gA, const float* modB, int scale_off, int shift_off, const float* gB) {
    const int gw = F.bid * NWAVES + F.wave, NGW = F.G * NWAVES;
    for (int r = gw; r < NTOK; r += NGW) {
        const int v = r < NCTX ? 0 : 1 + ((r - NCTX) >> 12);
        const float* xr = r < NCTX ? xin_ctx + (size_t)r * DM : xin_lat + (size_t)(r - NCTX) * DM;
        f32x4 x[8];
#pragma unroll
        for (int j = 0; j < 8; ++j) x[j] = *(const f32x4*)(xr + (F.lane + 64 * j) * 4);
        if (o0) {
            f32x4 o[8]; float ss = 0.f;
#pragma unroll
            for (int j = 0; j < 8; ++j) { const u32x2 pa = *(const u32x2*)(o0 + (size_t)r * DM + (F.lane + 64 * j) * 4), pb = *(const u32x2*)(o1 + (size_t)r * DM + (F.lane + 64 * j) * 4);
                o[j] = (f32x4){bf_lo(pa.x) + bf_lo(pb.x), bf_hi(pa.x) + bf_hi(pb.x), bf_lo(pa.y) + bf_lo(pb.y), bf_hi(pa.y) + bf_hi(pb.y)};
                ss += (o[j][0] * o[j][0] + o[j][1] * o[j][1]) + (o[j][2] * o[j][2] + o[j][3] * o[j][3]); }
            const float rs = 1.0f / sqrtf(wave_sum(ss) * (1.0f / DM) + EPS);
#pragma unroll
            for (int j = 0; j < 8; ++j) { const int c = (F.lane + 64 * j) * 4; const f32x4 ga = *(const f32x4*)(gA + c), gt = *(const f32x4*)(modA + (size_t)v * 12288 + gate_off + c);
                x[j] += gt * (o[j] * rs * ga); }
        }
#pragma unroll
        for (int j = 0; j < 8; ++j) *(f32x4*)(X + (size_t)r * DM + (F.lane + 64 * j) * 4) = x[j];
        if (gB) {
            float ss = 0.f;
#pragma unroll
            for (int j = 0; j < 8; ++j) ss += (x[j][0] * x[j][0] + x[j][1] * x[j][1]) + (x[j][2] * x[j][2] + x[j][3] * x[j][3]);
            const float rs = 1.0f / sqrtf(wave_sum(ss) * (1.0f / DM) + EPS);
#pragma unroll
            for (int j = 0; j < 8; ++j) { const int c = (F.lane + 64 * j) * 4; const f32x4 gb = *(const f32x4*)(gB + c);
                const f32x4 sc = *(const f32x4*)(modB + (size_t)v * 12288 + scale_off + c), sh = *(const f32x4*)(modB + (size_t)v * 12288 + shift_off + c);
                const f32x4 h = (x[j] * rs * gb) * (sc + 1.0f) + sh;
                u32x2 w; w.x = cvt_pk_bf16(h[0], h[1]); w.y = cvt_pk_bf16(h[2], h[3]);
                *(u32x2*)(H + (size_t)r * LDH + c) = w; }
        }
    }
}

struct RopeCS { float c0, s0, c1, s1; };
__device__ __forceinline__ RopeCS rope_cs128(int lane, int prow, int pcol) {
    const int i0 = (2 * lane) & 31; const float pos = (float)((lane >> 5) ? pcol : prow);
    const float r0 = pos * __builtin_amdgcn_exp2f(-(float)i0 * (13.287712379549449f / 32.0f)) * 0.15915494309189535f;
    const float r1 = pos * __builtin_amdgcn_exp2f(-(float)(i0 + 1) * (13.287712379549449f / 32.0f)) * 0.15915494309189535f;
    RopeCS t; t.c0 = __builtin_amdgcn_cosf(r0); t.s0 = __builtin_amdgcn_sinf(r0); t.c1 = __builtin_amdgcn_cosf(r1); t.s1 = __builtin_amdgcn_sinf(r1);
    if ((lane & 16) == 0) { t.s0 = -t.s0; t.s1 = -t.s1; }
    return t;
}
__device__ __forceinline__ RopeCS rope_cs64(int g, int prow, int pcol) {
    const int i0 = (2 * g) & 15; const float pos = (float)((g >> 4) ? pcol : prow);
    const float r0 = pos * __builtin_amdgcn_exp2f(-(float)i0 * (13.287712379549449f / 16.0f)) * 0.15915494309189535f;
    const float r1 = pos * __builtin_amdgcn_exp2f(-(float)(i0 + 1) * (13.287712379549449f / 16.0f)) * 0.15915494309189535f;
    RopeCS t; t.c0 = __builtin_amdgcn_cosf(r0); t.s0 = __builtin_amdgcn_sinf(r0); t.c1 = __builtin_amdgcn_cosf(r1); t.s1 = __builtin_amdgcn_sinf(r1);
    if ((g & 8) == 0) { t.s0 = -t.s0; t.s1 = -t.s1; }
    return t;
}
__device__ __forceinline__ void rope128(float& y0, float& y1, const RopeCS& t) { const float p0 = swz_xor<16>(y0), p1 = swz_xor<16>(y1); y0 = y0 * t.c0 + p0 * t.s0; y1 = y1 * t.c1 + p1 * t.s1; }
__device__ __forceinline__ void rope64(float& y0, float& y1, const RopeCS& t) { const float p0 = swz_xor<8>(y0), p1 = swz_xor<8>(y1); y0 = y0 * t.c0 + p0 * t.s0; y1 = y1 * t.c1 + p1 * t.s1; }
struct PPRow { unsigned uq[10], uv[2], ub[8], ukr; u32x4 ucq; u32x2 ukv; };
__device__ __forceinline__ void pp_load(PPRow& R, const unsigned* P32, int lane) {
#pragma unroll
    for (int hd = 0; hd < 10; ++hd) R.uq[hd] = P32[hd * 64 + lane];
#pragma unroll
    for (int j = 0; j < 2; ++j) R.uv[j] = P32[C_AV / 2 + j * 64 + lane];
#pragma unroll
    for (int hd = 0; hd < 8; ++hd) R.ub[hd] = P32[C_BQ / 2 + hd * 64 + lane];
    R.ucq = *(const u32x4*)(P32 + C_CQL / 2 + 4 * lane); R.ukv = *(const u32x2*)(P32 + C_CKV / 2 + 2 * lane); R.ukr = P32[C_CKR / 2 + (lane & 31)];
}
template <bool DRY>
__device__ __forceinline__ void phase_postproj(const Ctx& F, int l) {
    CParams& P = *F.p; unsigned char* ws = P.ws;
    bf16_t* PROJ = (bf16_t*)(ws + WS_PROJ); bf16_t* KA = (bf16_t*)(ws + WS_KA); bf16_t* VA = (bf16_t*)(ws + WS_VA); bf16_t* CKV = (bf16_t*)(ws + WS_CKV); bf16_t* KR = (bf16_t*)(ws + WS_KROPE);
    const int gw = F.bid * NWAVES + F.wave, NGW = F.G * NWAVES, lane = F.lane;
    const f32x2 qn = *(const f32x2*)(P.in[I_AQN] + l * 128 + 2 * lane), kn = *(const f32x2*)(P.in[I_AKN] + l * 128 + 2 * lane);
    const f32x4 mq0 = *(const f32x4*)(P.in[I_MQN] + l * 512 + 8 * lane), mq1 = *(const f32x4*)(P.in[I_MQN] + l * 512 + 8 * lane + 4), mkv = *(const f32x4*)(P.in[I_MKVN] + l * 256 + 4 * lane);
    PPRow cur, nxt;
    if (gw < NTOK) pp_load(cur, (const unsigned*)(PROJ + (size_t)gw * LDP), lane);
    for (int r = gw; r < NTOK; r += NGW) {
        if (r + NGW < NTOK) pp_load(nxt, (const unsigned*)(PROJ + (size_t)(r + NGW) * LDP), lane);
        const bool lat = r >= NCTX; const int lr = r - NCTX, b = lr >> 12, n = lr & 4095, prow = n >> 6, pcol = n & 63;
        const int arow = lat ? NCTX + b * KVL + n : r;
        const int cb = r >> 8, cs = r & 255;
        unsigned* P32 = DRY ? (unsigned*)((bf16_t*)(ws + WS_PART) + (size_t)r * 5632) : (unsigned*)(PROJ + (size_t)r * LDP);
        RopeCS t128, t64;
        if (lat) { t128 = rope_cs128(lane, prow, pcol); t64 = rope_cs64(lane & 31, prow, pcol); }
        float y0[10], y1[10], ss[10];
#pragma unroll
        for (int hd = 0; hd < 10; ++hd) { y0[hd] = bf_lo(cur.uq[hd]); y1[hd] = bf_hi(cur.uq[hd]); ss[hd] = y0[hd] * y0[hd] + y1[hd] * y1[hd]; }
#pragma unroll
        for (int hd = 0; hd < 10; ++hd) ss[hd] = wave_sum(ss[hd]);
#pragma unroll
        for (int hd = 0; hd < 10; ++hd) {
            const float rs = 1.0f / sqrtf(ss[hd] * (1.0f / 128.0f) + EPS); const f32x2 gn = hd < 8 ? qn : kn;
            float a0 = y0[hd] * rs * gn[0], a1 = y1[hd] * rs * gn[1];
            if (lat) rope128(a0, a1, t128);
            if (hd < 8) P32[hd * 64 + lane] = cvt_pk_bf16(a0, a1);
            else { const int kvh = hd - 8; ((unsigned*)(KA + (size_t)arow * 256))[kvh * 64 + lane] = cvt_pk_bf16(a0, a1);
                if (!lat) *(f32x2*)(P.out + O_NAK + (((size_t)cb * 4 + l) * 256 + cs) * 256 + kvh * 128 + 2 * lane) = (f32x2){a0, a1}; }
        }
#pragma unroll
        for (int j = 0; j < 2; ++j) { const unsigned u = cur.uv[j]; ((unsigned*)(VA + (size_t)arow * 256))[j * 64 + lane] = u;
            if (!lat) *(f32x2*)(P.out + O_NAV + (((size_t)cb * 4 + l) * 256 + cs) * 256 + j * 128 + 2 * lane) = (f32x2){bf_lo(u), bf_hi(u)}; }
#pragma unroll
        for (int hd = 0; hd < 8; ++hd) {
            if (!lat && hd < 4) continue;
            float a0 = bf_lo(cur.ub[hd]), a1 = bf_hi(cur.ub[hd]);
            if (lat) rope128(a0, a1, t128);
            if (hd >= 4) { a0 *= 0.08838834764831845f; a1 *= 0.08838834764831845f; }
            P32[C_BQ / 2 + hd * 64 + lane] = cvt_pk_bf16(a0, a1);
        }
        { u32x4 u = cur.ucq;
          float y[8] = {bf_lo(u.x), bf_hi(u.x), bf_lo(u.y), bf_hi(u.y), bf_lo(u.z), bf_hi(u.z), bf_lo(u.w), bf_hi(u.w)}; float s2 = 0.f;
#pragma unroll
          for (int i = 0; i < 8; ++i) s2 += y[i] * y[i];
          const float rs = 1.0f / sqrtf(wave_sum(s2) * (1.0f / 512.0f) + EPS);
          u.x = cvt_pk_bf16(y[0] * rs * mq0[0], y[1] * rs * mq0[1]); u.y = cvt_pk_bf16(y[2] * rs * mq0[2], y[3] * rs * mq0[3]);
          u.z = cvt_pk_bf16(y[4] * rs * mq1[0], y[5] * rs * mq1[1]); u.w = cvt_pk_bf16(y[6] * rs * mq1[2], y[7] * rs * mq1[3]);
          *(u32x4*)(P32 + C_CQL / 2 + 4 * lane) = u; }
        { const u32x2 u = cur.ukv;
          float y[4] = {bf_lo(u.x), bf_hi(u.x), bf_lo(u.y), bf_hi(u.y)};
          const float rs = 1.0f / sqrtf(wave_sum((y[0] * y[0] + y[1] * y[1]) + (y[2] * y[2] + y[3] * y[3])) * (1.0f / 256.0f) + EPS);
#pragma unroll
          for (int i = 0; i < 4; ++i) y[i] *= rs * mkv[i];
          u32x2 w; w.x = cvt_pk_bf16(y[0], y[1]); w.y = cvt_pk_bf16(y[2], y[3]);
          *(u32x2*)(CKV + (size_t)arow * 256 + 4 * lane) = w;
          if (!lat) *(f32x4*)(P.out + O_NCKV + (((size_t)cb * 4 + l) * 256 + cs) * 256 + 4 * lane) = (f32x4){y[0], y[1], y[2], y[3]}; }
        { float a0 = bf_lo(cur.ukr), a1 = bf_hi(cur.ukr);
          if (lat) rope64(a0, a1, t64);
          if (lane < 32) { ((unsigned*)(KR + (size_t)arow * 64))[lane] = cvt_pk_bf16(a0, a1);
              if (!lat) *(f32x2*)(P.out + O_NKR + (((size_t)cb * 4 + l) * 256 + cs) * 64 + 2 * lane) = (f32x2){a0, a1}; } }
        cur = nxt;
    }
    for (int r = gw; r < 1024; r += NGW) {
        const int b = r >> 9, j = r & 511; const size_t arow = NCTX + (size_t)b * KVL + 4096 + j; const size_t src = ((size_t)b * 4 + l) * 512 + j;
        { const f32x4 k = *(const f32x4*)(P.in[I_CAK] + src * 256 + 4 * lane), v = *(const f32x4*)(P.in[I_CAV] + src * 256 + 4 * lane), c = *(const f32x4*)(P.in[I_CCKV] + src * 256 + 4 * lane);
          u32x2 w; w.x = cvt_pk_bf16(k[0], k[1]); w.y = cvt_pk_bf16(k[2], k[3]); *(u32x2*)(KA + arow * 256 + 4 * lane) = w;
          w.x = cvt_pk_bf16(v[0], v[1]); w.y = cvt_pk_bf16(v[2], v[3]); *(u32x2*)(VA + arow * 256 + 4 * lane) = w;
          w.x = cvt_pk_bf16(c[0], c[1]); w.y = cvt_pk_bf16(c[2], c[3]); *(u32x2*)(CKV + arow * 256 + 4 * lane) = w; }
        if (lane < 16) { const f32x4 k = *(const f32x4*)(P.in[I_CKR] + src * 64 + 4 * lane); u32x2 w; w.x = cvt_pk_bf16(k[0], k[1]); w.y = cvt_pk_bf16(k[2], k[3]); *(u32x2*)(KR + arow * 64 + 4 * lane) = w; }
    }
}

__device__ __forceinline__ float log_sigmoid_(float x) { return -__logf(1.0f + __expf(-x)); }
template <int SCALE_MODE>
__device__ __forceinline__ void stage_vtile(LAS char* dst, const bf16_t* src, int ld, int tid, float lg2, int jbase) {
#pragma unroll
    for (int i = 0; i < 2; ++i) { const int p = tid + 512 * i, k = p >> 4, c8 = (p & 15) * 8;
        u32x4 u = *(const u32x4*)(src + (size_t)k * ld + c8);
        if (SCALE_MODE != 0) { const float jj = (float)(jbase + k); const float f = __builtin_amdgcn_exp2f(lg2 * (SCALE_MODE == 1 ? (127.0f - jj) : jj));
            u.x = cvt_pk_bf16(bf_lo(u.x) * f, bf_hi(u.x) * f); u.y = cvt_pk_bf16(bf_lo(u.y) * f, bf_hi(u.y) * f); u.z = cvt_pk_bf16(bf_lo(u.z) * f, bf_hi(u.z) * f); u.w = cvt_pk_bf16(bf_lo(u.w) * f, bf_hi(u.w) * f); }
        *(LAS u32x4*)(dst + att::v_st(k, c8)) = u; }
}
__device__ __forceinline__ void ret_kv_unit(const Ctx& F, int l, int u) {
    CParams& P = *F.p; unsigned char* ws = P.ws;
    const int c = u >> 2, h = u & 3, row0 = c * 128, tid = F.tid, lane = F.lane, w = F.wave;
    const bf16_t* PROJ = (const bf16_t*)(ws + WS_PROJ);
    const float lgf2 = log_sigmoid_(P.in[I_RDF][l * 4 + h]) * 1.4426950408889634f, lgb2 = log_sigmoid_(P.in[I_RDB][l * 4 + h]) * 1.4426950408889634f;
    LAS char* lds = (LAS char*)F.lds;
#pragma nounroll
    for (int jt = 0; jt < 2; ++jt) {
        const bf16_t* ksrc = PROJ + (size_t)(row0 + jt * 64) * LDP + C_BK + h * 128;
        stage_vtile<1>(lds + jt * 16384, ksrc, LDP, tid, lgf2, jt * 64);
        stage_vtile<2>(lds + 32768 + jt * 16384, ksrc, LDP, tid, lgb2, jt * 64);
#pragma nounroll
        for (int eh = 0; eh < 2; ++eh) stage_vtile<0>(lds + 65536 + (jt * 2 + eh) * 16384, PROJ + (size_t)(row0 + jt * 64) * LDP + C_BV + h * 256 + eh * 128, LDP, tid, 0.f, 0);
    }
    __syncthreads();
    const int dblk = w & 3, eh = w >> 2;
    f32x16 accF[4] = {}, accB[4] = {};
#pragma nounroll
    for (int jt = 0; jt < 2; ++jt) {
        const int vbF = (int)(uintptr_t)lds + jt * 16384 + att::v_rd_base(lane) + dblk * 512, vbB = 32768 + vbF, vbV = 65536 + (jt * 2 + eh) * 16384 + att::v_rd_base(lane);
#define KVSTEP(KS) do { \
        const s16x4 fl = att::tr_read<att::v_rd_off(0, KS, 0)>(vbF), fh = att::tr_read<att::v_rd_off(0, KS, 1)>(vbF), bl = att::tr_read<att::v_rd_off(0, KS, 0)>(vbB), bh = att::tr_read<att::v_rd_off(0, KS, 1)>(vbB); \
        const s16x4 v0l = att::tr_read<att::v_rd_off(0, KS, 0)>(vbV), v0h = att::tr_read<att::v_rd_off(0, KS, 1)>(vbV), v1l = att::tr_read<att::v_rd_off(1, KS, 0)>(vbV), v1h = att::tr_read<att::v_rd_off(1, KS, 1)>(vbV); \
        const s16x4 v2l = att::tr_read<att::v_rd_off(2, KS, 0)>(vbV), v2h = att::tr_read<att::v_rd_off(2, KS, 1)>(vbV), v3l = att::tr_read<att::v_rd_off(3, KS, 0)>(vbV), v3h = att::tr_read<att::v_rd_off(3, KS, 1)>(vbV); \
        asm volatile("s_waitcnt lgkmcnt(0)" ::: "memory"); SBAR(); \
        const bf16x8 af = PKLH(fl, fh), ab = PKLH(bl, bh), b0 = PKLH(v0l, v0h), b1 = PKLH(v1l, v1h), b2 = PKLH(v2l, v2h), b3 = PKLH(v3l, v3h); \
        accF[0] = __builtin_amdgcn_mfma_f32_32x32x16_bf16(af, b0, accF[0], 0, 0, 0); accB[0] = __builtin_amdgcn_mfma_f32_32x32x16_bf16(ab, b0, accB[0], 0, 0, 0); \
        accF[1] = __builtin_amdgcn_mfma_f32_32x32x16_bf16(af, b1, accF[1], 0, 0, 0); accB[1] = __builtin_amdgcn_mfma_f32_32x32x16_bf16(ab, b1, accB[1], 0, 0, 0); \
        accF[2] = __builtin_amdgcn_mfma_f32_32x32x16_bf16(af, b2, accF[2], 0, 0, 0); accB[2] = __builtin_amdgcn_mfma_f32_32x32x16_bf16(ab, b2, accB[2], 0, 0, 0); \
        accF[3] = __builtin_amdgcn_mfma_f32_32x32x16_bf16(af, b3, accF[3], 0, 0, 0); accB[3] = __builtin_amdgcn_mfma_f32_32x32x16_bf16(ab, b3, accB[3], 0, 0, 0); } while (0)
        KVSTEP(0); KVSTEP(1); KVSTEP(2); KVSTEP(3);
#undef KVSTEP
    }
    float* RKV = (float*)(ws + WS_RKV) + ((size_t)(c * 4 + h) * 2) * RET_ST;
    const int r32 = lane & 31, hi = lane >> 5;
#pragma unroll
    for (int r = 0; r < 16; ++r) { const int d = dblk * 32 + att::crow(r, hi);
#pragma unroll
        for (int eb = 0; eb < 4; ++eb) { const int e = eh * 128 + eb * 32 + r32; RKV[(size_t)d * 256 + e] = accF[eb][r]; RKV[RET_ST + (size_t)d * 256 + e] = accB[eb][r]; } }
    __syncthreads();
}
__device__ __forceinline__ void phase_scan(const Ctx& F, int l, bool do_rope) {
    CParams& P = *F.p; unsigned char* ws = P.ws;
    float* RKV = (float*)(ws + WS_RKV); bf16_t* RS = (bf16_t*)(ws + WS_RS);
    for (int it = F.bid; it < 2304; it += F.G) {
        const bool lat = it < 256; const int q = lat ? it : it - 256; const int combo = q >> 4, slab = q & 15;
        const int dir = combo & 1, h = (combo >> 1) & 3, sb = combo >> 3; const size_t e0 = (size_t)slab * 2048 + F.tid * 4;
        const float cd = __expf(128.0f * log_sigmoid_(P.in[dir ? I_RDB : I_RDF][l * 4 + h]));
        if (lat) {
            f32x4 s = *(const f32x4*)(P.in[dir ? I_SRB : I_SRF] + (((size_t)sb * 4 + l) * 4 + h) * RET_ST + e0);
            for (int t = 0; t < 32; ++t) { const int n = dir ? 31 - t : t; const size_t base = ((size_t)((32 + sb * 32 + n) * 4 + h) * 2 + dir) * RET_ST + e0;
                u32x2 w; w.x = cvt_pk_bf16(s[0], s[1]); w.y = cvt_pk_bf16(s[2], s[3]); *(u32x2*)(RS + base) = w;
                s = s * cd + *(const f32x4*)(RKV + base); }
        } else {
            f32x4 s = {0.f, 0.f, 0.f, 0.f};
#pragma unroll
            for (int t = 0; t < 2; ++t) { const int n = dir ? 1 - t : t; const size_t base = ((size_t)((sb * 2 + n) * 4 + h) * 2 + dir) * RET_ST + e0;
                u32x2 w; w.x = cvt_pk_bf16(s[0], s[1]); w.y = cvt_pk_bf16(s[2], s[3]); *(u32x2*)(RS + base) = w;
                s = s * cd + *(const f32x4*)(RKV + base); }
            *(f32x4*)(P.out + (dir ? O_NRB : O_NRF) + (((size_t)sb * 4 + l) * 4 + h) * RET_ST + e0) = s;
        }
    }
    bf16_t* CQ = (bf16_t*)(ws + WS_CQ);
    const int gw = F.bid * NWAVES + F.wave, NGW = F.G * NWAVES, lane = F.lane;
    if (do_rope) for (int r = NCTX + gw; r < NTOK; r += NGW) {
        const int n = (r - NCTX) & 4095, prow = n >> 6, pcol = n & 63; const RopeCS t64 = rope_cs64(lane & 31, prow, pcol);
        unsigned uu[4];
#pragma unroll
        for (int j = 0; j < 4; ++j) uu[j] = *((const unsigned*)(CQ + (size_t)r * LDCQ + ((lane >> 5) + 2 * j) * 192 + 128) + (lane & 31));
#pragma unroll
        for (int j = 0; j < 4; ++j) { float y0 = bf_lo(uu[j]), y1 = bf_hi(uu[j]); rope64(y0, y1, t64); *((unsigned*)(CQ + (size_t)r * LDCQ + ((lane >> 5) + 2 * j) * 192 + 128) + (lane & 31)) = cvt_pk_bf16(y0, y1); }
    }
}
__device__ __forceinline__ void ret_out_unit(const Ctx& F, int l, int u) {
    CParams& P = *F.p; unsigned char* ws = P.ws;
    const int c = u >> 2, h = u & 3, row0 = c * 128, tid = F.tid, lane = F.lane, w = F.wave, r32 = lane & 31, hi = lane >> 5;
    const bf16_t* PROJ = (const bf16_t*)(ws + WS_PROJ); const bf16_t* RS = (const bf16_t*)(ws + WS_RS) + ((size_t)(c * 4 + h) * 2) * RET_ST;
    const float lgf2 = log_sigmoid_(P.in[I_RDF][l * 4 + h]) * 1.4426950408889634f, lgb2 = log_sigmoid_(P.in[I_RDB][l * 4 + h]) * 1.4426950408889634f;
    LAS char* lds = (LAS char*)F.lds;
    const int qblk = w & 3, eh = w >> 2, qi = qblk * 32 + r32;
    const int ldsb = (int)(uintptr_t)lds;
    const bf16_t* Qw = PROJ + (size_t)(row0 + qi) * LDP + C_BQ + h * 128 + hi * 8;
#pragma nounroll
    for (int jt = 0; jt < 2; ++jt) {
        const int sr = tid >> 4, sc = (tid & 15) * 8;
        const bf16_t* ksrc = PROJ + (size_t)(row0 + jt * 64) * LDP + C_BK + h * 128;
        *(LAS bf16x8*)(lds + jt * 16384 + KSWZ(sr, sc * 2)) = *reinterpret_cast<const bf16x8*>(ksrc + (size_t)sr * LDP + sc);
        *(LAS bf16x8*)(lds + jt * 16384 + KSWZ(32 + sr, sc * 2)) = *reinterpret_cast<const bf16x8*>(ksrc + (size_t)(32 + sr) * LDP + sc);
#pragma nounroll
        for (int e2 = 0; e2 < 2; ++e2) stage_vtile<0>(lds + 32768 + (jt * 2 + e2) * 16384, PROJ + (size_t)(row0 + jt * 64) * LDP + C_BV + h * 256 + e2 * 128, LDP, tid, 0.f, 0);
    }
    __syncthreads();
    f32x16 o[4] = {};
    {
        bf16x8 qr[8];
#pragma unroll
        for (int d0 = 0; d0 < 8; ++d0) qr[d0] = *reinterpret_cast<const bf16x8*>(Qw + d0 * 16);
#pragma nounroll
        for (int jt = 0; jt < 2; ++jt) {
            f32x16 p0, p1; att::qkt<128>(p0, p1, lds + jt * 16384, lds, qr, r32, hi);
#pragma unroll
            for (int r = 0; r < 16; ++r) {
                const int j0 = jt * 64 + att::crow(r, hi), j1 = j0 + 32; const int d0 = qi - j0, d1 = qi - j1;
                const float w0 = d0 > 0 ? __builtin_amdgcn_exp2f(lgf2 * (float)d0) : (d0 < 0 ? __builtin_amdgcn_exp2f(lgb2 * (float)(-d0)) : 2.0f);
                const float w1 = d1 > 0 ? __builtin_amdgcn_exp2f(lgf2 * (float)d1) : (d1 < 0 ? __builtin_amdgcn_exp2f(lgb2 * (float)(-d1)) : 2.0f);
                p0[r] *= w0; p1[r] *= w1; }
            bf16x8 pa0, pa1, pa2, pa3; att::p_to_frags(p0, p1, pa0, pa1, pa2, pa3);
            att::pv_d0(o, ldsb + 32768 + (jt * 2 + eh) * 16384 + att::v_rd_base(lane), pa0, pa1, pa2, pa3);
        }
    }
    __syncthreads();
#pragma nounroll
    for (int t = 0; t < 8; ++t) stage_vtile<0>(lds + t * 16384, RS + (size_t)(t >> 2) * RET_ST + (size_t)(((t >> 1) & 1) * 64) * 256 + (t & 1) * 128, 256, tid, 0.f, 0);
    __syncthreads();
    {
        const float ff = __builtin_amdgcn_exp2f(lgf2 * (float)(qi + 1)), fb = __builtin_amdgcn_exp2f(lgb2 * (float)(128 - qi));
#pragma nounroll
        for (int sd = 0; sd < 4; ++sd) { const float f = (sd >> 1) ? fb : ff; const int dt = sd & 1; bf16x8 pa[4];
#pragma unroll
            for (int k = 0; k < 4; ++k) { const u32x4 q4 = *reinterpret_cast<const u32x4*>(Qw + (dt * 4 + k) * 16); u32x4 s4;
                s4.x = cvt_pk_bf16(bf_lo(q4.x) * f, bf_hi(q4.x) * f); s4.y = cvt_pk_bf16(bf_lo(q4.y) * f, bf_hi(q4.y) * f); s4.z = cvt_pk_bf16(bf_lo(q4.z) * f, bf_hi(q4.z) * f); s4.w = cvt_pk_bf16(bf_lo(q4.w) * f, bf_hi(q4.w) * f);
                pa[k] = *reinterpret_cast<const bf16x8*>(&s4); }
            att::pv_d0(o, ldsb + (sd * 2 + eh) * 16384 + att::v_rd_base(lane), pa[0], pa[1], pa[2], pa[3]); }
    }
    LAS float* rsum = (LAS float*)(F.lds + LDS_RS_OFF);
    float ss[16];
#pragma unroll
    for (int r = 0; r < 16; ++r) { float s = 0.f;
#pragma unroll
        for (int d0 = 0; d0 < 4; ++d0) s += o[d0][r] * o[d0][r];
        s += swz_xor<1>(s); s += swz_xor<2>(s); s += swz_xor<4>(s); s += swz_xor<8>(s); s += swz_xor<16>(s); ss[r] = s; }
    if (r32 == 0) {
#pragma unroll
        for (int r = 0; r < 16; ++r) rsum[eh * 128 + qblk * 32 + att::crow(r, hi)] = ss[r]; }
    __syncthreads();
    const float* gn = P.in[I_RGN] + l * 1024 + h * 256; bf16_t* OB = (bf16_t*)(ws + WS_OABC + SZ_O1);
#pragma unroll
    for (int r = 0; r < 16; ++r) { const int i = qblk * 32 + att::crow(r, hi);
        const float rs = 1.0f / sqrtf((rsum[i] + rsum[128 + i]) * (1.0f / 256.0f) + EPS);
#pragma unroll
        for (int d0 = 0; d0 < 4; ++d0) { const int e = eh * 128 + d0 * 32 + r32;
            const float g = __uint_as_float((unsigned)PROJ[(size_t)(row0 + i) * LDP + C_BG + h * 256 + e] << 16);
            OB[(size_t)(row0 + i) * LDO + h * 256 + e] = (bf16_t)(cvt_pk_bf16(o[d0][r] * rs * gn[e] * siluf_(g), 0.f) & 0xffffu); } }
    __syncthreads();
}

constexpr int NPH_L = 11, NPH = 2 + DEPTH * NPH_L;
__global__ void __launch_bounds__(NTHR, 2) mega(Params prm) {
    extern __shared__ __attribute__((aligned(16))) unsigned char lds_raw[];
    Ctx F; F.lds = (LAS unsigned char*)lds_raw; F.tid = threadIdx.x; F.lane = F.tid & 63; F.wave = __builtin_amdgcn_readfirstlane(F.tid >> 6); F.bid = blockIdx.x; F.G = gridDim.x; F.p = (CParams*)__builtin_amdgcn_kernarg_segment_ptr();
    unsigned char* ws = F.p->ws;
    for (int u = F.tid; u < 128; u += NTHR) ((LAS unsigned*)(F.lds + LDSCTL_OFF))[u] = 0u;
    __syncthreads();
    const int lo = F.p->ph_lo, hi = F.p->ph_hi; const bool multi = (hi - lo) > 1;
    XcdBarrier bar; bar.bar = (unsigned*)(ws + WS_CTL); bar.x = 0; bar.st = nullptr;
    if (multi) bar = xcd_barrier_post((unsigned*)(ws + WS_CTL), (volatile LAS unsigned*)(F.lds + LDSCTL_OFF + 32));
#ifndef SUB_MASK
#define SUB_MASK 15
#endif
#ifndef PH_MASK
#define PH_MASK 0xFFFF
#endif
#ifndef DUP_MASK
#define DUP_MASK 0
#endif
#define REPS(bit) ((DUP_MASK & (bit)) ? 2 : 1)
#define IN(k) (lo <= (k) && (k) < hi)
#define RELANE() do { int l_; asm volatile("v_mbcnt_lo_u32_b32 %0, -1, 0\n\tv_mbcnt_hi_u32_b32 %0, -1, %0" : "=v"(l_)); F.lane = l_; F.tid = F.wave * 64 + l_; } while (0)
#define FRESH() do { int l_; asm volatile("v_mbcnt_lo_u32_b32 %0, -1, 0\n\tv_mbcnt_hi_u32_b32 %0, -1, %0" : "=v"(l_)); F.lane = l_; F.tid = F.wave * 64 + l_; CParams* kp_ = (CParams*)__builtin_amdgcn_kernarg_segment_ptr(); asm volatile("" : "+s"(kp_)); F.p = kp_; } while (0)
#define SEAM(k) do { if (IN(k) && IN((k) + 1)) xcd_barrier(bar, F.tid == 0); } while (0)
    float* X = F.p->out;
    const float* MOD = (const float*)(ws + WS_MOD);
    bf16_t* H = (bf16_t*)(ws + WS_H); bf16_t* PROJ = (bf16_t*)(ws + WS_PROJ);
    float* PART = (float*)(ws + WS_PART);

    if ((PH_MASK & 1) && IN(0)) _Pragma("nounroll") for (int rp = 0; rp < REPS(1); ++rp) { FRESH(); convert_layer(F, 0, 0, F.G); SEAM(0); }
    if ((PH_MASK & 2) && IN(1)) { FRESH(); norm_phase(F, F.p->in[I_XP], F.p->in[I_XS], nullptr, nullptr, X, H, nullptr, 0, nullptr, MOD, 2048, 0, F.p->in[I_GPMIX]); SEAM(1); }

    for (int l = 0; l < DEPTH; ++l) {
        const int pb = 2 + l * NPH_L; const float* MODL = MOD + (size_t)l * 3 * 12288;
        if ((PH_MASK & 4) && IN(pb + 0)) _Pragma("nounroll") for (int rp = 0; rp < REPS(4); ++rp) { FRESH();
            pg8::EpiBf16<0> E{PROJ, LDP, 0};
            pg8::gemm_phase<pg8::EpiBf16<0>, NTOK, NPROJ, LDH, LDH, DM, 1, false, 0, 0>(F.lds, F.tid, H, ws + WS_WIN + l * SZ_WIN, F.G, F.bid, E);
            SEAM(pb + 0);
        }
        if ((PH_MASK & 8) && IN(pb + 1)) _Pragma("nounroll") for (int rp = 0; rp < REPS(8); ++rp) { FRESH(); if (REPS(8) == 2 && rp == 0) phase_postproj<true>(F, l); else phase_postproj<false>(F, l); SEAM(pb + 1); }
        if ((PH_MASK & 16) && IN(pb + 2)) _Pragma("nounroll") for (int rp = 0; rp < REPS(16); ++rp) { FRESH();
            if (SUB_MASK & 1) { pg8::EpiBf16<0> E{(bf16_t*)(ws + WS_CQ), LDCQ, 0};
              pg8::gemm_phase<pg8::EpiBf16<0>, NTOK, 1536, LDP, 512, 512, 1, false, 0, 0>(F.lds, F.tid, PROJ + C_CQL, ws + WS_WUQ + l * SZ_WUQ, F.G, F.bid, E); }
            if (SUB_MASK & 2) { FRESH(); pg8::EpiBf16<0> E{(bf16_t*)(ws + WS_KVUP), LDKV, 0};
              pg8::gemm_phase<pg8::EpiBf16<0>, NALL, 2048, 256, 256, 256, 1, false, 0, 0>(F.lds, F.tid, ws + WS_CKV, ws + WS_WUKV + l * SZ_WUKV, F.G, F.G - 1 - F.bid, E); }
            if (SUB_MASK & 4) { FRESH(); for (int u = F.bid; u < 384; u += F.G) { RELANE(); ret_kv_unit(F, l, u); } }
            FRESH();
            if (SUB_MASK & 8) for (int u = F.bid; u < 384; u += F.G) {
                RELANE(); int row0, kv0, seq, h;
                if (u < 256) { const int b = u >> 7; h = (u >> 4) & 7; row0 = NCTX + b * 4096 + (u & 15) * 256; kv0 = NCTX + b * KVL; seq = KVL; }
                else { const int s = (u - 256) >> 3; h = (u - 256) & 7; row0 = s * 256; kv0 = s * 256; seq = 256; }
                att::attn_dma<128, LDP, 256, 256, LDO>(PROJ + (size_t)row0 * LDP + C_AQ + h * 128, (const bf16_t*)(ws + WS_KA) + (size_t)kv0 * 256 + (h >> 2) * 128, nullptr,
                    (const bf16_t*)(ws + WS_VA) + (size_t)kv0 * 256 + (h >> 2) * 128, (bf16_t*)(ws + WS_OABC) + (size_t)row0 * LDO + h * 128, seq, (LAS char*)F.lds, (LAS float*)(F.lds + LDS_WSCR_OFF), F.tid);
            }
            SEAM(pb + 2);
        }
        if ((PH_MASK & 32) && IN(pb + 3)) _Pragma("nounroll") for (int rp = 0; rp < REPS(32); ++rp) { FRESH(); phase_scan(F, l, rp == 0); SEAM(pb + 3); }
        if ((PH_MASK & 64) && IN(pb + 4)) _Pragma("nounroll") for (int rp = 0; rp < REPS(64); ++rp) { FRESH();
            FRESH();
            if (SUB_MASK & 2) for (int u = (F.bid + F.G / 2) % F.G; u < 384; u += F.G) {
                RELANE(); int row0, kv0, seq, h;
                if (u < 256) { const int b = u >> 7; h = (u >> 4) & 7; row0 = NCTX + b * 4096 + (u & 15) * 256; kv0 = NCTX + b * KVL; seq = KVL; }
                else { const int s = (u - 256) >> 3; h = (u - 256) & 7; row0 = s * 256; kv0 = s * 256; seq = 256; }
                att::attn_dma<192, LDCQ, LDKV, LDKV, LDO>((const bf16_t*)(ws + WS_CQ) + (size_t)row0 * LDCQ + h * 192, (const bf16_t*)(ws + WS_KVUP) + (size_t)kv0 * LDKV + h * 256,
                    (const bf16_t*)(ws + WS_KROPE) + (size_t)kv0 * 64, (const bf16_t*)(ws + WS_KVUP) + (size_t)kv0 * LDKV + h * 256 + 128,
                    (bf16_t*)(ws + WS_OABC + 2 * SZ_O1) + (size_t)row0 * LDO + h * 128, seq, (LAS char*)F.lds, (LAS float*)(F.lds + LDS_WSCR_OFF), F.tid);
            }
            FRESH();
            if (SUB_MASK & 4) for (int u = (F.bid + F.G / 2) % F.G; u < 384; u += F.G) { RELANE(); ret_out_unit(F, l, u); }
            SEAM(pb + 4);
        }
        if ((PH_MASK & 128) && IN(pb + 5)) _Pragma("nounroll") for (int rp = 0; rp < REPS(128); ++rp) { FRESH();
            pg8::EpiBranch E{PROJ + C_GATE, LDP, (bf16_t*)PART, (bf16_t*)(ws + WS_MERGED)};
            pg8::gemm_phase<pg8::EpiBranch, NTOK, DM, LDO, LDO, 1024, 3, true, SZ_O1, SZ_WBR1>(F.lds, F.tid, ws + WS_OABC, ws + WS_WBR + (size_t)l * 3 * SZ_WBR1, F.G, F.bid, E);
            if (l + 1 < DEPTH && rp == 0) { FRESH(); const int first = (F.G > 192 && F.G < 384) ? 384 - F.G : 0; if (F.bid >= first) convert_layer(F, l + 1, first, F.G - first); }
            SEAM(pb + 5);
        }
        if ((PH_MASK & 256) && IN(pb + 6)) _Pragma("nounroll") for (int rp = 0; rp < REPS(256); ++rp) { FRESH();
            pg8::EpiBf16<0> E{(bf16_t*)PART, DM, (size_t)NTOK * DM};
            pg8::gemm_phase<pg8::EpiBf16<0>, NTOK, DM, LDH, LDH, 1024, 2, false, 2048, 2048>(F.lds, F.tid, ws + WS_MERGED, ws + WS_WOUT + l * SZ_WOUT, F.G, F.bid, E);
            SEAM(pb + 6);
        }
        if ((PH_MASK & 512) && IN(pb + 7)) _Pragma("nounroll") for (int rp = 0; rp < REPS(512); ++rp) { FRESH();
            norm_phase(F, X, X + (size_t)NCTX * DM, (const bf16_t*)PART, (const bf16_t*)PART + (size_t)NTOK * DM, (REPS(512) == 2 && rp == 0) ? (float*)PROJ : X, (REPS(512) == 2 && rp == 0) ? (bf16_t*)(ws + WS_PROJ + SZ_PART1) : H, MODL, 4096, F.p->in[I_GPOMIX] + l * DM, MODL, 8192, 6144, F.p->in[I_GPMLP] + l * DM);
            SEAM(pb + 7);
        }
        if ((PH_MASK & 1024) && IN(pb + 8)) _Pragma("nounroll") for (int rp = 0; rp < REPS(1024); ++rp) { FRESH();
            pg8::EpiBf16<1> E{PROJ, LDU, 0};
            pg8::gemm_phase<pg8::EpiBf16<1>, NTOK, DFF, LDH, LDH, DM, 1, false, 0, 0>(F.lds, F.tid, H, ws + WS_WUP + l * SZ_WUP, F.G, F.bid, E);
            SEAM(pb + 8);
        }
        if ((PH_MASK & 2048) && IN(pb + 9)) _Pragma("nounroll") for (int rp = 0; rp < REPS(2048); ++rp) { FRESH();
            pg8::EpiBf16<0> E{(bf16_t*)PART, DM, (size_t)NTOK * DM};
            pg8::gemm_phase<pg8::EpiBf16<0>, NTOK, DM, LDU, LDU, 4096, 2, false, 8192, 8192>(F.lds, F.tid, PROJ, ws + WS_WDN + l * SZ_WDN, F.G, F.bid, E);
            SEAM(pb + 9);
        }
        if ((PH_MASK & 4096) && IN(pb + 10)) _Pragma("nounroll") for (int rp = 0; rp < REPS(4096); ++rp) { FRESH();
            const bool more = (l + 1 < DEPTH);
            norm_phase(F, X, X + (size_t)NCTX * DM, (const bf16_t*)PART, (const bf16_t*)PART + (size_t)NTOK * DM, (REPS(4096) == 2 && rp == 0) ? (float*)PROJ : X, (REPS(4096) == 2 && rp == 0) ? (bf16_t*)(ws + WS_PROJ + SZ_PART1) : H, MODL, 10240, F.p->in[I_GPOMLP] + l * DM,
                       MODL + 3 * 12288, 2048, 0, more ? F.p->in[I_GPMIX] + (l + 1) * DM : nullptr);
            SEAM(pb + 10);
        }
    }
#undef IN
#undef SEAM
}

#ifndef MK_MULTI
#define MK_MULTI 0
#endif
extern "C" void kernel_launch(void* const* d_in, const int* in_sizes, int n_in, void* d_out, int out_size, void* d_ws, size_t ws_size, hipStream_t stream) {
    static int grid = 0;
    if (grid == 0) {
        if (n_in != 32 || out_size != (int)O_END || ws_size < WS_END) { fprintf(stderr, "kernel_launch: unexpected shapes: n_in %d out %d ws %zu (need %zu)\n", n_in, out_size, ws_size, (size_t)WS_END); grid = -1; return; }
        int dev = 0, cus = 0, per_cu = 0;
        if (hipGetDevice(&dev) != hipSuccess || hipDeviceGetAttribute(&cus, hipDeviceAttributeMultiprocessorCount, dev) != hipSuccess) { grid = -1; return; }
        if (hipFuncSetAttribute((const void*)mega, hipFuncAttributeMaxDynamicSharedMemorySize, LDS_BYTES) != hipSuccess) { fprintf(stderr, "kernel_launch: hipFuncSetAttribute failed\n"); grid = -1; return; }
        if (hipOccupancyMaxActiveBlocksPerMultiprocessor(&per_cu, (const void*)mega, NTHR, LDS_BYTES) != hipSuccess || per_cu < 1) fprintf(stderr, "kernel_launch: occupancy query says %d\n", per_cu);
        (void)hipGetLastError();
        grid = cus;
    }
    if (grid < 0) return;
    (void)hipMemsetAsync((char*)d_ws + WS_CTL, 0, CTL_BYTES, stream);
    Params p{};
    for (int i = 0; i < 32; ++i) p.in[i] = (const float*)d_in[i];
    p.out = (float*)d_out; p.ws = (unsigned char*)d_ws;
#if MK_MULTI
    for (int k = 0; k < NPH; ++k) { p.ph_lo = k; p.ph_hi = k + 1; hipLaunchKernelGGL(mega, dim3(grid), dim3(NTHR), LDS_BYTES, stream, p); }
#else
    p.ph_lo = 0; p.ph_hi = NPH;
    hipLaunchKernelGGL(mega, dim3(grid), dim3(NTHR), LDS_BYTES, stream, p);
#endif
    const hipError_t le = hipPeekAtLastError();
    if (le != hipSuccess) fprintf(stderr, "kernel_launch: launch failed: %s\n", hipGetErrorName(le));
}
```

Baseline: 9.774 ms.

## Keep branch accumulators in registers, split weight conversion, prefetch norm rows

```diff
diff --git a/kernel.hip b/kernel.hip
--- a/kernel.hip
+++ b/kernel.hip
@@ -159,9 +159,9 @@
 }
 
 template <int ACT  > struct EpiBf16 {
-    static constexpr bool PERM = true;
+    static constexpr bool PERM = true, KEEP = false;
     bf16_t* O; int ldc; size_t zstride;
-    __device__ __forceinline__ void operator()(const f32x4 (&acc)[2][2][4][2], const Unit& u, int wr, int wc, int fr, int fq) const {
+    __device__ __forceinline__ void operator()(f32x4 (&acc)[2][2][4][2], const Unit& u, int wr, int wc, int fr, int fq) const {
         const int row0 = u.pm * BM + wr * 64 + fr; const int col0 = u.pn * BM + wc * 32 + 8 * fq; bf16_t* Oz = O + (size_t)u.z * zstride;
 #pragma unroll
         for (int ai = 0; ai < 2; ++ai)
@@ -177,9 +177,9 @@
     }
 };
 struct EpiF32Z {
-    static constexpr bool PERM = false;
+    static constexpr bool PERM = false, KEEP = false;
     float* C; int ldc; size_t zstride;
-    __device__ __forceinline__ void operator()(const f32x4 (&acc)[2][2][4][2], const Unit& u, int wr, int wc, int fr, int fq) const {
+    __device__ __forceinline__ void operator()(f32x4 (&acc)[2][2][4][2], const Unit& u, int wr, int wc, int fr, int fq) const {
         const int row0 = u.pm * BM + wr * 64 + fr, col0 = u.pn * BM + wc * 32 + 4 * fq; float* Cz = C + (size_t)u.z * zstride;
 #pragma unroll
         for (int ai = 0; ai < 2; ++ai)
@@ -192,33 +192,35 @@
     }
 };
 struct EpiBranch {
-    static constexpr bool PERM = true;
+    static constexpr bool PERM = true, KEEP = true;
     const bf16_t* gates; int ldg;
-    bf16_t* scr; bf16_t* O;
-    __device__ __forceinline__ void operator()(const f32x4 (&acc)[2][2][4][2], const Unit& u, int wr, int wc, int fr, int fq) const {
-        const int row0 = u.pm * BM + wr * 64 + fr; const int col0 = u.pn * BM + wc * 32 + 8 * fq;
+    bf16_t* O;
+    __device__ __forceinline__ void operator()(f32x4 (&acc)[2][2][4][2], const Unit& u, int wr, int wc, int fr, int fq) const {
+        const int row0 = u.pm * BM + wr * 64 + fr; const int col0 = u.pn * BM + wc * 32 + 8 * fq; const bool last = (u.z == 2);
 #pragma unroll
         for (int ai = 0; ai < 2; ++ai)
 #pragma unroll
             for (int mp = 0; mp < 2; ++mp) {
-                u32x4 g[2][2], s[2][2];
+                u32x4 g[2][2], gn[2][2];
 #pragma unroll
                 for (int mm = 0; mm < 2; ++mm)
 #pragma unroll
                     for (int bj = 0; bj < 2; ++bj) { const size_t row = (size_t)(row0 + ai * HALF + (mp * 2 + mm) * 16); const int col = col0 + bj * HALF;
                         g[mm][bj] = *(const u32x4*)(gates + row * ldg + (size_t)u.z * 2048 + col);
-                        if (u.z != 0) s[mm][bj] = *(const u32x4*)(scr + row * 2048 + col); }
+                        if (!last) gn[mm][bj] = *(const u32x4*)(gates + row * ldg + (size_t)(u.z + 1) * 2048 + col); }
 #pragma unroll
                 for (int mm = 0; mm < 2; ++mm)
 #pragma unroll
                     for (int bj = 0; bj < 2; ++bj) { const int m = mp * 2 + mm; const size_t row = (size_t)(row0 + ai * HALF + m * 16); const int col = col0 + bj * HALF;
                         const u32x4 gg = g[mm][bj]; f32x4 v0 = acc[ai][bj][m][0], v1 = acc[ai][bj][m][1];
-                        v0[0] *= sigmoidf_(bf_lo(gg.x)); v0[1] *= sigmoidf_(bf_hi(gg.x)); v0[2] *= sigmoidf_(bf_lo(gg.y)); v0[3] *= sigmoidf_(bf_hi(gg.y));
-                        v1[0] *= sigmoidf_(bf_lo(gg.z)); v1[1] *= sigmoidf_(bf_hi(gg.z)); v1[2] *= sigmoidf_(bf_lo(gg.w)); v1[3] *= sigmoidf_(bf_hi(gg.w));
-                        if (u.z != 0) { const u32x4 ss = s[mm][bj]; v0[0] += bf_lo(ss.x); v0[1] += bf_hi(ss.x); v0[2] += bf_lo(ss.y); v0[3] += bf_hi(ss.y);
-                            v1[0] += bf_lo(ss.z); v1[1] += bf_hi(ss.z); v1[2] += bf_lo(ss.w); v1[3] += bf_hi(ss.w); }
-                        u32x4 w; w.x = cvt_pk_bf16(v0[0], v0[1]); w.y = cvt_pk_bf16(v0[2], v0[3]); w.z = cvt_pk_bf16(v1[0], v1[1]); w.w = cvt_pk_bf16(v1[2], v1[3]);
-                        if (u.z != 2) *(u32x4*)(scr + row * 2048 + col) = w; else *(u32x4*)(O + row * LDH + col) = w; }
+                        float f[8] = {sigmoidf_(bf_lo(gg.x)), sigmoidf_(bf_hi(gg.x)), sigmoidf_(bf_lo(gg.y)), sigmoidf_(bf_hi(gg.y)), sigmoidf_(bf_lo(gg.z)), sigmoidf_(bf_hi(gg.z)), sigmoidf_(bf_lo(gg.w)), sigmoidf_(bf_hi(gg.w))};
+                        if (!last) { const u32x4 nn = gn[mm][bj];
+                            f[0] *= 1.0f + fast_exp(fminf(-bf_lo(nn.x), 40.f)); f[1] *= 1.0f + fast_exp(fminf(-bf_hi(nn.x), 40.f)); f[2] *= 1.0f + fast_exp(fminf(-bf_lo(nn.y), 40.f)); f[3] *= 1.0f + fast_exp(fminf(-bf_hi(nn.y), 40.f));
+                            f[4] *= 1.0f + fast_exp(fminf(-bf_lo(nn.z), 40.f)); f[5] *= 1.0f + fast_exp(fminf(-bf_hi(nn.z), 40.f)); f[6] *= 1.0f + fast_exp(fminf(-bf_lo(nn.w), 40.f)); f[7] *= 1.0f + fast_exp(fminf(-bf_hi(nn.w), 40.f)); }
+                        v0[0] *= f[0]; v0[1] *= f[1]; v0[2] *= f[2]; v0[3] *= f[3]; v1[0] *= f[4]; v1[1] *= f[5]; v1[2] *= f[6]; v1[3] *= f[7];
+                        if (!last) { acc[ai][bj][m][0] = v0; acc[ai][bj][m][1] = v1; }
+                        else { u32x4 w; w.x = cvt_pk_bf16(v0[0], v0[1]); w.y = cvt_pk_bf16(v0[2], v0[3]); w.z = cvt_pk_bf16(v1[0], v1[1]); w.w = cvt_pk_bf16(v1[2], v1[3]);
+                            *(u32x4*)(O + row * LDH + col) = w; } }
             }
     }
 };
@@ -288,6 +290,7 @@
         if constexpr (ALIGN_EPI) { if (wr == 0) PG8_BAR; }
         E(acc, cur, wr, wc, fr, fq);
         if (!has_next) break;
+        if (!(Epi::KEEP && cur.z + 1 < NZ)) {
 #pragma unroll
         for (int a = 0; a < 2; ++a)
 #pragma unroll
@@ -296,6 +299,7 @@
                 for (int m = 0; m < 4; ++m)
 #pragma unroll
                     for (int n = 0; n < 2; ++n) acc[a][b][m][n] = (f32x4){0.f, 0.f, 0.f, 0.f};
+        }
         cur = nxt; cA = nA; cB = nB; ++ui;
         if constexpr (ALIGN_EPI) { if (wr == 1) PG8_BAR; }
     }
@@ -654,9 +658,9 @@
     if (r < I_UP) return TItem{P.in[I_WUP] + (size_t)l * 2048 * 8192, (bf16_t*)(ws + WS_WUP + l * SZ_WUP), 2048, 8192, LDH, 1 << 30, 0}; r -= I_UP;
     return TItem{P.in[I_WDN] + (size_t)l * 8192 * 2048, (bf16_t*)(ws + WS_WDN + l * SZ_WDN), 8192, 2048, LDU, 1 << 30, 0};
 }
-__device__ __forceinline__ void convert_layer(const Ctx& F, const int l, const int b0, const int nb) {
+__device__ __forceinline__ void convert_layer(const Ctx& F, const int l, const int b0, const int nb, const bool do_mod, const int it_lo, const int it_hi) {
     CParams& P = *F.p; unsigned char* ws = P.ws; const int bi = F.bid - b0;
-    {
+    if (do_mod) {
         LAS float* sv = (LAS float*)F.lds;
         LAS float* red = (LAS float*)(F.lds + 32768);
         for (int i = F.tid; i < 3 * 2048; i += NTHR) { const int v = i >> 11, k = i & 2047; const float x = (v == 0) ? P.in[I_CCTX][k] : P.in[I_C][(v - 1) * 2048 + k]; sv[i] = siluf_(x); }
@@ -682,12 +686,12 @@
     {
         LAS float* scr = (LAS float*)(F.lds + F.wave * 16384);
         const int gw = bi * NWAVES + F.wave, NGW = nb * NWAVES;
-        constexpr int PER_L = 32 * 362 + 8 * 48 + 4 * 64 + 3 * 16 * 64 + 32 * 64 + 32 * 256 + 128 * 64;
+        const int PER_L = it_hi;
         f32x4 va[8], vb[8], vc[8];
 #define TI_LOAD(buf, itx) do { if ((itx) < PER_L) { int r_ = (itx); const TItem t_ = ti_decode(P, ws, l, r_); ti_load(buf, t_, r_, F.lane); } } while (0)
 #define TI_STORE(buf, itx) do { if ((itx) < PER_L) { int r_ = (itx); const TItem t_ = ti_decode(P, ws, l, r_); ti_store(buf, t_, r_, F.lane, scr); } } while (0)
-        TI_LOAD(va, gw); TI_LOAD(vb, gw + NGW);
-        for (int it = gw; it < PER_L; it += 3 * NGW) {
+        TI_LOAD(va, it_lo + gw); TI_LOAD(vb, it_lo + gw + NGW);
+        for (int it = it_lo + gw; it < PER_L; it += 3 * NGW) {
             TI_LOAD(vc, it + 2 * NGW); TI_STORE(va, it);
             TI_LOAD(va, it + 3 * NGW); TI_STORE(vb, it + NGW);
             TI_LOAD(vb, it + 4 * NGW); TI_STORE(vc, it + 2 * NGW);
@@ -697,19 +701,31 @@
     }
 }
 
+struct NRow { f32x4 x[8]; u32x2 pa[8], pb[8]; };
+__device__ __forceinline__ void nrow_load(NRow& R, int r, int lane, const float* xin_ctx, const float* xin_lat, const bf16_t* o0, const bf16_t* o1) {
+    const float* xr = r < NCTX ? xin_ctx + (size_t)r * DM : xin_lat + (size_t)(r - NCTX) * DM;
+#pragma unroll
+    for (int j = 0; j < 8; ++j) R.x[j] = *(const f32x4*)(xr + (lane + 64 * j) * 4);
+    if (o0) {
+#pragma unroll
+        for (int j = 0; j < 8; ++j) { R.pa[j] = *(const u32x2*)(o0 + (size_t)r * DM + (lane + 64 * j) * 4); R.pb[j] = *(const u32x2*)(o1 + (size_t)r * DM + (lane + 64 * j) * 4); }
+    }
+}
 __device__ __forceinline__ void norm_phase(const Ctx& F, const float* xin_ctx, const float* xin_lat, const bf16_t* o0, const bf16_t* o1, float* X, bf16_t* H,
                                            const float* modA, int gate_off, const float* gA, const float* modB, int scale_off, int shift_off, const float* gB) {
     const int gw = F.bid * NWAVES + F.wave, NGW = F.G * NWAVES;
+    NRow cur, nxt;
+    if (gw < NTOK) nrow_load(cur, gw, F.lane, xin_ctx, xin_lat, o0, o1);
     for (int r = gw; r < NTOK; r += NGW) {
+        if (r + NGW < NTOK) nrow_load(nxt, r + NGW, F.lane, xin_ctx, xin_lat, o0, o1);
         const int v = r < NCTX ? 0 : 1 + ((r - NCTX) >> 12);
-        const float* xr = r < NCTX ? xin_ctx + (size_t)r * DM : xin_lat + (size_t)(r - NCTX) * DM;
         f32x4 x[8];
 #pragma unroll
-        for (int j = 0; j < 8; ++j) x[j] = *(const f32x4*)(xr + (F.lane + 64 * j) * 4);
+        for (int j = 0; j < 8; ++j) x[j] = cur.x[j];
         if (o0) {
             f32x4 o[8]; float ss = 0.f;
 #pragma unroll
-            for (int j = 0; j < 8; ++j) { const u32x2 pa = *(const u32x2*)(o0 + (size_t)r * DM + (F.lane + 64 * j) * 4), pb = *(const u32x2*)(o1 + (size_t)r * DM + (F.lane + 64 * j) * 4);
+            for (int j = 0; j < 8; ++j) { const u32x2 pa = cur.pa[j], pb = cur.pb[j];
                 o[j] = (f32x4){bf_lo(pa.x) + bf_lo(pb.x), bf_hi(pa.x) + bf_hi(pb.x), bf_lo(pa.y) + bf_lo(pb.y), bf_hi(pa.y) + bf_hi(pb.y)};
                 ss += (o[j][0] * o[j][0] + o[j][1] * o[j][1]) + (o[j][2] * o[j][2] + o[j][3] * o[j][3]); }
             const float rs = 1.0f / sqrtf(wave_sum(ss) * (1.0f / DM) + EPS);
@@ -717,8 +733,9 @@
             for (int j = 0; j < 8; ++j) { const int c = (F.lane + 64 * j) * 4; const f32x4 ga = *(const f32x4*)(gA + c), gt = *(const f32x4*)(modA + (size_t)v * 12288 + gate_off + c);
                 x[j] += gt * (o[j] * rs * ga); }
         }
-#pragma unroll
-        for (int j = 0; j < 8; ++j) *(f32x4*)(X + (size_t)r * DM + (F.lane + 64 * j) * 4) = x[j];
+        if (X) {
+#pragma unroll
+            for (int j = 0; j < 8; ++j) *(f32x4*)(X + (size_t)r * DM + (F.lane + 64 * j) * 4) = x[j]; }
         if (gB) {
             float ss = 0.f;
 #pragma unroll
@@ -731,6 +748,7 @@
                 u32x2 w; w.x = cvt_pk_bf16(h[0], h[1]); w.y = cvt_pk_bf16(h[2], h[3]);
                 *(u32x2*)(H + (size_t)r * LDH + c) = w; }
         }
+        cur = nxt;
     }
 }
 
@@ -897,9 +915,14 @@
         const float cd = __expf(128.0f * log_sigmoid_(P.in[dir ? I_RDB : I_RDF][l * 4 + h]));
         if (lat) {
             f32x4 s = *(const f32x4*)(P.in[dir ? I_SRB : I_SRF] + (((size_t)sb * 4 + l) * 4 + h) * RET_ST + e0);
-            for (int t = 0; t < 32; ++t) { const int n = dir ? 31 - t : t; const size_t base = ((size_t)((32 + sb * 32 + n) * 4 + h) * 2 + dir) * RET_ST + e0;
-                u32x2 w; w.x = cvt_pk_bf16(s[0], s[1]); w.y = cvt_pk_bf16(s[2], s[3]); *(u32x2*)(RS + base) = w;
-                s = s * cd + *(const f32x4*)(RKV + base); }
+#pragma nounroll
+            for (int t0 = 0; t0 < 32; t0 += 8) { f32x4 kv[8];
+#pragma unroll
+                for (int q = 0; q < 8; ++q) { const int n = dir ? 31 - (t0 + q) : (t0 + q); kv[q] = *(const f32x4*)(RKV + ((size_t)((32 + sb * 32 + n) * 4 + h) * 2 + dir) * RET_ST + e0); }
+#pragma unroll
+                for (int q = 0; q < 8; ++q) { const int n = dir ? 31 - (t0 + q) : (t0 + q); const size_t base = ((size_t)((32 + sb * 32 + n) * 4 + h) * 2 + dir) * RET_ST + e0;
+                    u32x2 w; w.x = cvt_pk_bf16(s[0], s[1]); w.y = cvt_pk_bf16(s[2], s[3]); *(u32x2*)(RS + base) = w;
+                    s = s * cd + kv[q]; } }
         } else {
             f32x4 s = {0.f, 0.f, 0.f, 0.f};
 #pragma unroll
@@ -993,6 +1016,7 @@
     __syncthreads();
 }
 
+constexpr int CONV_PER_L = 32 * 362 + 8 * 48 + 4 * 64 + 3 * 16 * 64 + 32 * 64 + 32 * 256 + 128 * 64, CONV_SPLIT = (CONV_PER_L * 42) / 100, CONV_SPLIT2 = (CONV_PER_L * 64) / 100;
 constexpr int NPH_L = 11, NPH = 2 + DEPTH * NPH_L;
 __global__ void __launch_bounds__(NTHR, 2) mega(Params prm) {
     extern __shared__ __attribute__((aligned(16))) unsigned char lds_raw[];
@@ -1022,14 +1046,18 @@
     bf16_t* H = (bf16_t*)(ws + WS_H); bf16_t* PROJ = (bf16_t*)(ws + WS_PROJ);
     float* PART = (float*)(ws + WS_PART);
 
-    if ((PH_MASK & 1) && IN(0)) _Pragma("nounroll") for (int rp = 0; rp < REPS(1); ++rp) { FRESH(); convert_layer(F, 0, 0, F.G); SEAM(0); }
-    if ((PH_MASK & 2) && IN(1)) { FRESH(); norm_phase(F, F.p->in[I_XP], F.p->in[I_XS], nullptr, nullptr, X, H, nullptr, 0, nullptr, MOD, 2048, 0, F.p->in[I_GPMIX]); SEAM(1); }
+    if ((PH_MASK & 1) && IN(0)) _Pragma("nounroll") for (int rp = 0; rp < REPS(1); ++rp) { FRESH(); convert_layer(F, 0, 0, F.G, true, 0, CONV_PER_L);
+        _Pragma("nounroll") for (int l2 = 1; l2 < DEPTH; ++l2) { FRESH(); convert_layer(F, l2, 0, F.G, false, CONV_SPLIT2, CONV_PER_L); }
+        SEAM(0); }
+    if ((PH_MASK & 2) && IN(1)) { FRESH(); norm_phase(F, F.p->in[I_XP], F.p->in[I_XS], nullptr, nullptr, nullptr, H, nullptr, 0, nullptr, MOD, 2048, 0, F.p->in[I_GPMIX]); SEAM(1); }
 
     for (int l = 0; l < DEPTH; ++l) {
         const int pb = 2 + l * NPH_L; const float* MODL = MOD + (size_t)l * 3 * 12288;
         if ((PH_MASK & 4) && IN(pb + 0)) _Pragma("nounroll") for (int rp = 0; rp < REPS(4); ++rp) { FRESH();
             pg8::EpiBf16<0> E{PROJ, LDP, 0};
             pg8::gemm_phase<pg8::EpiBf16<0>, NTOK, NPROJ, LDH, LDH, DM, 1, false, 0, 0>(F.lds, F.tid, H, ws + WS_WIN + l * SZ_WIN, F.G, F.bid, E);
+            if (l + 1 < DEPTH && rp == 0) { constexpr int NU = (NTOK / 256) * (NPROJ / 256); const int first = NU % F.G;
+                if (first > 0 && F.bid >= first) { FRESH(); convert_layer(F, l + 1, first, F.G - first, false, CONV_SPLIT, CONV_SPLIT2); } }
             SEAM(pb + 0);
         }
         if ((PH_MASK & 8) && IN(pb + 1)) _Pragma("nounroll") for (int rp = 0; rp < REPS(8); ++rp) { FRESH(); if (REPS(8) == 2 && rp == 0) phase_postproj<true>(F, l); else phase_postproj<false>(F, l); SEAM(pb + 1); }
@@ -1042,7 +1070,7 @@
             FRESH();
             if (SUB_MASK & 8) for (int u = F.bid; u < 384; u += F.G) {
                 RELANE(); int row0, kv0, seq, h;
-                if (u < 256) { const int b = u >> 7; h = (u >> 4) & 7; row0 = NCTX + b * 4096 + (u & 15) * 256; kv0 = NCTX + b * KVL; seq = KVL; }
+                if (u < 256) { const int uu = (F.G == 256) ? ((u & 7) * 32 + (u >> 3)) : u; const int b = uu >> 7; h = (uu >> 4) & 7; row0 = NCTX + b * 4096 + (uu & 15) * 256; kv0 = NCTX + b * KVL; seq = KVL; }
                 else { const int s = (u - 256) >> 3; h = (u - 256) & 7; row0 = s * 256; kv0 = s * 256; seq = 256; }
                 att::attn_dma<128, LDP, 256, 256, LDO>(PROJ + (size_t)row0 * LDP + C_AQ + h * 128, (const bf16_t*)(ws + WS_KA) + (size_t)kv0 * 256 + (h >> 2) * 128, nullptr,
                     (const bf16_t*)(ws + WS_VA) + (size_t)kv0 * 256 + (h >> 2) * 128, (bf16_t*)(ws + WS_OABC) + (size_t)row0 * LDO + h * 128, seq, (LAS char*)F.lds, (LAS float*)(F.lds + LDS_WSCR_OFF), F.tid);
@@ -1052,9 +1080,9 @@
         if ((PH_MASK & 32) && IN(pb + 3)) _Pragma("nounroll") for (int rp = 0; rp < REPS(32); ++rp) { FRESH(); phase_scan(F, l, rp == 0); SEAM(pb + 3); }
         if ((PH_MASK & 64) && IN(pb + 4)) _Pragma("nounroll") for (int rp = 0; rp < REPS(64); ++rp) { FRESH();
             FRESH();
-            if (SUB_MASK & 2) for (int u = (F.bid + F.G / 2) % F.G; u < 384; u += F.G) {
+            if (SUB_MASK & 2) for (int u = F.bid; u < 384; u += F.G) {
                 RELANE(); int row0, kv0, seq, h;
-                if (u < 256) { const int b = u >> 7; h = (u >> 4) & 7; row0 = NCTX + b * 4096 + (u & 15) * 256; kv0 = NCTX + b * KVL; seq = KVL; }
+                if (u < 256) { const int uu = (F.G == 256) ? ((u & 7) * 32 + (u >> 3)) : u; const int b = uu >> 7; h = (uu >> 4) & 7; row0 = NCTX + b * 4096 + (uu & 15) * 256; kv0 = NCTX + b * KVL; seq = KVL; }
                 else { const int s = (u - 256) >> 3; h = (u - 256) & 7; row0 = s * 256; kv0 = s * 256; seq = 256; }
                 att::attn_dma<192, LDCQ, LDKV, LDKV, LDO>((const bf16_t*)(ws + WS_CQ) + (size_t)row0 * LDCQ + h * 192, (const bf16_t*)(ws + WS_KVUP) + (size_t)kv0 * LDKV + h * 256,
                     (const bf16_t*)(ws + WS_KROPE) + (size_t)kv0 * 64, (const bf16_t*)(ws + WS_KVUP) + (size_t)kv0 * LDKV + h * 256 + 128,
@@ -1065,9 +1093,9 @@
             SEAM(pb + 4);
         }
         if ((PH_MASK & 128) && IN(pb + 5)) _Pragma("nounroll") for (int rp = 0; rp < REPS(128); ++rp) { FRESH();
-            pg8::EpiBranch E{PROJ + C_GATE, LDP, (bf16_t*)PART, (bf16_t*)(ws + WS_MERGED)};
+            pg8::EpiBranch E{PROJ + C_GATE, LDP, (bf16_t*)(ws + WS_MERGED)};
             pg8::gemm_phase<pg8::EpiBranch, NTOK, DM, LDO, LDO, 1024, 3, true, SZ_O1, SZ_WBR1>(F.lds, F.tid, ws + WS_OABC, ws + WS_WBR + (size_t)l * 3 * SZ_WBR1, F.G, F.bid, E);
-            if (l + 1 < DEPTH && rp == 0) { FRESH(); const int first = (F.G > 192 && F.G < 384) ? 384 - F.G : 0; if (F.bid >= first) convert_layer(F, l + 1, first, F.G - first); }
+            if (l + 1 < DEPTH && rp == 0) { FRESH(); const int first = (F.G > 192 && F.G < 384) ? 384 - F.G : 0; if (F.bid >= first) convert_layer(F, l + 1, first, F.G - first, true, 0, CONV_SPLIT); }
             SEAM(pb + 5);
         }
         if ((PH_MASK & 256) && IN(pb + 6)) _Pragma("nounroll") for (int rp = 0; rp < REPS(256); ++rp) { FRESH();
@@ -1076,7 +1104,7 @@
             SEAM(pb + 6);
         }
         if ((PH_MASK & 512) && IN(pb + 7)) _Pragma("nounroll") for (int rp = 0; rp < REPS(512); ++rp) { FRESH();
-            norm_phase(F, X, X + (size_t)NCTX * DM, (const bf16_t*)PART, (const bf16_t*)PART + (size_t)NTOK * DM, (REPS(512) == 2 && rp == 0) ? (float*)PROJ : X, (REPS(512) == 2 && rp == 0) ? (bf16_t*)(ws + WS_PROJ + SZ_PART1) : H, MODL, 4096, F.p->in[I_GPOMIX] + l * DM, MODL, 8192, 6144, F.p->in[I_GPMLP] + l * DM);
+            norm_phase(F, l == 0 ? F.p->in[I_XP] : X, l == 0 ? F.p->in[I_XS] : X + (size_t)NCTX * DM, (const bf16_t*)PART, (const bf16_t*)PART + (size_t)NTOK * DM, (REPS(512) == 2 && rp == 0) ? (float*)PROJ : X, (REPS(512) == 2 && rp == 0) ? (bf16_t*)(ws + WS_PROJ + SZ_PART1) : H, MODL, 4096, F.p->in[I_GPOMIX] + l * DM, MODL, 8192, 6144, F.p->in[I_GPMLP] + l * DM);
             SEAM(pb + 7);
         }
         if ((PH_MASK & 1024) && IN(pb + 8)) _Pragma("nounroll") for (int rp = 0; rp < REPS(1024); ++rp) { FRESH();
```

New measurement: 9.447 ms. 3.3% less time.
